# Kernel tuning notes

Measured on AMD Instinct MI355X. Metric: run time of the kernel, lower is better.

The kernel has to match this reference:

```python
"""Interleaved hybrid backbone for a diffusion / flow-matching generator over latent tokens.

Layer i uses token mixer (i mod 2): 0 = bidirectional Conformer convolution module,
1 = bidirectional multi-scale retention (RetNet, chunkwise-recurrent form). Every layer is
followed by a dense SwiGLU FFN. All sub-layers are pre-RMSNorm with adaLN modulation
(shift, scale, gate from SiLU(c) for latent tokens, SiLU(c_ctx) for context tokens) and plain
residual adds; one final RMSNorm on the latent stream.

The context sequence is an un-noised prefix of the same trunk (same weights). Context tokens
read only context tokens; latent tokens read all context tokens and all latent tokens:
  * convolution module: context and latent are two separate sequences (zero padding each);
  * retention: one context scan per direction, and each latent scan starts from its own
    direction's final context state.

Inputs:  x (BATCH, SEQ, D_MODEL), c (BATCH, D_MODEL), ctx (BATCH, CTX_LEN, D_MODEL),
         c_ctx (D_MODEL,), plus per-layer parameters stacked along a leading layer axis.
Output:  latent stream (BATCH, SEQ, D_MODEL).
"""
import jax, jax.numpy as jnp
from jax import lax

D_MODEL = 1024
BATCH = 1
SEQ = 16384
DEPTH = 4

CTX_LEN = 256
GRID_W = 64
N_MIXERS = 2
CONV_KERNEL = 31
CONV_PAD = CONV_KERNEL // 2
RET_HEADS = 4
RET_DK = D_MODEL // RET_HEADS
RET_DV = 2 * RET_DK
RET_QK_W = RET_HEADS * RET_DK
RET_V_W = RET_HEADS * RET_DV
RET_IN_W = 2 * RET_QK_W + 3 * RET_V_W
RET_CHUNK = 128
ROPE_BASE = 10000.0
D_FF = -(-8 * D_MODEL // (3 * 256)) * 256
NORM_EPS = 1e-6
LN_EPS = 1e-5


def rms_norm(x, g):
    xf = x.astype(jnp.float32)
    y = xf * lax.rsqrt(jnp.mean(jnp.square(xf), axis=-1, keepdims=True) + NORM_EPS)
    return y.astype(x.dtype) * g


def layer_norm(x, g, b):
    xf = x.astype(jnp.float32)
    mu = jnp.mean(xf, axis=-1, keepdims=True)
    var = jnp.mean(jnp.square(xf - mu), axis=-1, keepdims=True)
    return ((xf - mu) * lax.rsqrt(var + LN_EPS)).astype(x.dtype) * g + b


def swiglu(h, w_in, w_out):
    gt, up = jnp.split(h @ w_in, 2, axis=-1)
    return (jax.nn.silu(gt) * up) @ w_out


def conv_module(h, pw1_w, pw1_b, dw_w, dw_b, ln_g, ln_b, pw2_w, pw2_b):
    """Conformer convolution module on one sequence h (B, T, D)."""
    a, gt = jnp.split(h @ pw1_w + pw1_b, 2, axis=-1)
    u = a * jax.nn.sigmoid(gt)
    u = lax.conv_general_dilated(
        u, dw_w[:, None, :].astype(u.dtype), window_strides=(1,),
        padding=[(CONV_PAD, CONV_PAD)], dimension_numbers=("NWC", "WIO", "NWC"),
        feature_group_count=D_MODEL) + dw_b
    u = jax.nn.silu(layer_norm(u, ln_g, ln_b))
    return u @ pw2_w + pw2_b


def axial_rope(n_rows):
    """2D axial rotary tables (T, RET_DK): first half of dims rotates by row, second by column."""
    row = jnp.repeat(jnp.arange(n_rows, dtype=jnp.float32), GRID_W)
    col = jnp.tile(jnp.arange(GRID_W, dtype=jnp.float32), n_rows)
    quarter = RET_DK // 4
    inv = ROPE_BASE ** (-jnp.arange(quarter, dtype=jnp.float32) / quarter)
    ar = row[:, None] * inv
    ac = col[:, None] * inv
    ang = jnp.concatenate([ar, ar, ac, ac], axis=-1)
    return jnp.cos(ang), jnp.sin(ang)


def apply_rope(t, cos, sin):
    r1, r2, c1, c2 = jnp.split(t, 4, axis=-1)
    rot = jnp.concatenate([-r2, r1, -c2, c1], axis=-1)
    return t * cos[None, :, None, :].astype(t.dtype) + rot * sin[None, :, None, :].astype(t.dtype)


def retention_scan(q, k, v, gamma, state0):
    """Chunkwise-recurrent retention. q, k: (B, H, T, DK); v: (B, H, T, DV); gamma: (H,);
    state0: (B, H, DK, DV) float32. Returns outputs (B, H, T, DV) float32 and final state."""
    b, h, t, _ = q.shape
    n = t // RET_CHUNK

    def chunks(a):
        return jnp.moveaxis(a.astype(jnp.float32).reshape(b, h, n, RET_CHUNK, a.shape[-1]), 2, 0)

    log_g = jnp.log(gamma.astype(jnp.float32))
    idx = jnp.arange(RET_CHUNK, dtype=jnp.float32)
    rel = idx[:, None] - idx[None, :]
    decay_intra = jnp.where(rel >= 0, jnp.exp(jnp.maximum(rel, 0.0)[None] * log_g[:, None, None]), 0.0)
    q_decay = jnp.exp((idx + 1.0)[None, :] * log_g[:, None])
    k_decay = jnp.exp((RET_CHUNK - 1.0 - idx)[None, :] * log_g[:, None])
    chunk_decay = jnp.exp(RET_CHUNK * log_g)[:, None, None]

    def step(state, qkv):
        qc, kc, vc = qkv
        scores = jnp.einsum('bhid,bhjd->bhij', qc, kc) * decay_intra
        out = (jnp.einsum('bhij,bhjv->bhiv', scores, vc)
               + jnp.einsum('bhid,bhdv->bhiv', qc, state) * q_decay[None, :, :, None])
        state = state * chunk_decay + jnp.einsum('bhjd,bhjv->bhdv', kc * k_decay[None, :, :, None], vc)
        return state, out

    state, out = lax.scan(step, state0, (chunks(q), chunks(k), chunks(v)))
    out = jnp.moveaxis(out, 0, 2).reshape(b, h, t, -1)
    return out, state


def head_norm(y):
    y = y * lax.rsqrt(jnp.mean(jnp.square(y), axis=-1, keepdims=True) + NORM_EPS)
    b, h, t, dv = y.shape
    return y.transpose(0, 2, 1, 3).reshape(b, t, h * dv)


def retention_mixer(h_lat, h_ctx, w_in, log2_eps, w_out, cos, sin, need_ctx_out):
    """Bidirectional multi-scale retention with context prefix state carry-over."""
    gamma = 1.0 - jnp.exp2(log2_eps.astype(jnp.float32))

    def project(h, rope):
        b, t, _ = h.shape
        q, k, v, gf, gb = jnp.split(
            h @ w_in, [RET_QK_W, 2 * RET_QK_W, 2 * RET_QK_W + RET_V_W, 2 * RET_QK_W + 2 * RET_V_W], axis=-1)
        q = q.reshape(b, t, RET_HEADS, RET_DK)
        k = k.reshape(b, t, RET_HEADS, RET_DK)
        if rope:
            q = apply_rope(q, cos, sin)
            k = apply_rope(k, cos, sin)
        k = k * (RET_DK ** -0.5)
        v = v.reshape(b, t, RET_HEADS, RET_DV)
        heads = lambda a: a.transpose(0, 2, 1, 3)
        return heads(q), heads(k), heads(v), gf, gb

    flip = lambda a: jnp.flip(a, axis=2)
    q_c, k_c, v_c, gf_c, gb_c = project(h_ctx, False)
    q_l, k_l, v_l, gf_l, gb_l = project(h_lat, True)
    zero = jnp.zeros((h_lat.shape[0], RET_HEADS, RET_DK, RET_DV), jnp.float32)

    yf_c, s_f = retention_scan(q_c, k_c, v_c, gamma[0], zero)
    yb_c, s_b = retention_scan(flip(q_c), flip(k_c), flip(v_c), gamma[1], zero)
    yf_l, _ = retention_scan(q_l, k_l, v_l, gamma[0], s_f)
    yb_l, _ = retention_scan(flip(q_l), flip(k_l), flip(v_l), gamma[1], s_b)

    def merge(yf, yb, gf, gb):
        y = jax.nn.silu(gf) * head_norm(yf).astype(gf.dtype) + jax.nn.silu(gb) * head_norm(yb).astype(gb.dtype)
        return y @ w_out

    out_lat = merge(yf_l, flip(yb_l), gf_l, gb_l)
    out_ctx = merge(yf_c, flip(yb_c), gf_c, gb_c) if need_ctx_out else None
    return out_lat, out_ctx


def setup_inputs(seed: int = 0) -> dict:
    key = jax.random.key(seed)
    ks = jax.random.split(key, 24)
    n_conv = (DEPTH + N_MIXERS - 1) // N_MIXERS
    n_ret = DEPTH // N_MIXERS
    nrm = lambda k, shape, fan_in, s=1.0: jax.random.normal(k, shape, jnp.float32) * (s * fan_in ** -0.5)
    gain = lambda k, shape: 1.0 + 0.02 * jax.random.normal(k, shape, jnp.float32)
    bias = lambda k, shape: 0.02 * jax.random.normal(k, shape, jnp.float32)
    log2_eps = (-5.0 - jnp.arange(RET_HEADS, dtype=jnp.float32))[None, None, :] \
        + 0.1 * jax.random.normal(ks[17], (n_ret, 2, RET_HEADS), jnp.float32)
    return {
        "x": jax.random.normal(ks[0], (BATCH, SEQ, D_MODEL), jnp.float32),
        "c": jax.random.normal(ks[1], (BATCH, D_MODEL), jnp.float32),
        "ctx": jax.random.normal(ks[2], (BATCH, CTX_LEN, D_MODEL), jnp.float32),
        "c_ctx": jax.random.normal(ks[3], (D_MODEL,), jnp.float32),
        "mod_w": nrm(ks[4], (DEPTH, D_MODEL, 6 * D_MODEL), D_MODEL, 0.5),
        "mod_b": bias(ks[5], (DEPTH, 6 * D_MODEL)),
        "norm1_g": gain(ks[6], (DEPTH, D_MODEL)),
        "norm2_g": gain(ks[7], (DEPTH, D_MODEL)),
        "conv_pw1_w": nrm(ks[8], (n_conv, D_MODEL, 2 * D_MODEL), D_MODEL),
        "conv_pw1_b": bias(ks[9], (n_conv, 2 * D_MODEL)),
        "conv_dw_w": nrm(ks[10], (n_conv, CONV_KERNEL, D_MODEL), CONV_KERNEL),
        "conv_dw_b": bias(ks[11], (n_conv, D_MODEL)),
        "conv_ln_g": gain(ks[12], (n_conv, D_MODEL)),
        "conv_ln_b": bias(ks[13], (n_conv, D_MODEL)),
        "conv_pw2_w": nrm(ks[14], (n_conv, D_MODEL, D_MODEL), D_MODEL),
        "conv_pw2_b": bias(ks[15], (n_conv, D_MODEL)),
        "ret_w_in": nrm(ks[16], (n_ret, D_MODEL, RET_IN_W), D_MODEL),
        "ret_log2_eps": log2_eps,
        "ret_w_out": nrm(ks[18], (n_ret, RET_V_W, D_MODEL), RET_V_W),
        "ffn_w_in": nrm(ks[19], (DEPTH, D_MODEL, 2 * D_FF), D_MODEL),
        "ffn_w_out": nrm(ks[20], (DEPTH, D_FF, D_MODEL), D_FF),
        "final_norm_g": gain(ks[21], (D_MODEL,)),
    }


def reference(x, c, ctx, c_ctx, mod_w, mod_b, norm1_g, norm2_g,
              conv_pw1_w, conv_pw1_b, conv_dw_w, conv_dw_b, conv_ln_g, conv_ln_b, conv_pw2_w, conv_pw2_b,
              ret_w_in, ret_log2_eps, ret_w_out, ffn_w_in, ffn_w_out, final_norm_g):
    n_tok = x.shape[1]
    ROWS = n_tok // GRID_W
    cos, sin = axial_rope(ROWS)
    silu_c = jax.nn.silu(c)[:, None, :]
    silu_cc = jax.nn.silu(c_ctx)
    ctx_s = ctx

    for i in range(DEPTH):
        last = i == DEPTH - 1
        j = i // N_MIXERS
        m_lat = jnp.split(silu_c @ mod_w[i] + mod_b[i], 6, axis=-1)
        m_ctx = jnp.split(silu_cc @ mod_w[i] + mod_b[i], 6, axis=-1)
        h_lat = rms_norm(x, norm1_g[i]) * (1 + m_lat[1]) + m_lat[0]

        if i % N_MIXERS == 0:
            conv_args = (conv_pw1_w[j], conv_pw1_b[j], conv_dw_w[j], conv_dw_b[j],
                         conv_ln_g[j], conv_ln_b[j], conv_pw2_w[j], conv_pw2_b[j])
            y_lat = conv_module(h_lat, *conv_args)
            if not last:
                h_ctx = rms_norm(ctx_s, norm1_g[i]) * (1 + m_ctx[1]) + m_ctx[0]
                y_ctx = conv_module(h_ctx, *conv_args)
        else:
            h_ctx = rms_norm(ctx_s, norm1_g[i]) * (1 + m_ctx[1]) + m_ctx[0]
            y_lat, y_ctx = retention_mixer(h_lat, h_ctx, ret_w_in[j], ret_log2_eps[j], ret_w_out[j],
                                           cos, sin, not last)

        x = x + m_lat[2] * y_lat
        x = x + m_lat[5] * swiglu(rms_norm(x, norm2_g[i]) * (1 + m_lat[4]) + m_lat[3], ffn_w_in[i], ffn_w_out[i])
        if not last:
            ctx_s = ctx_s + m_ctx[2] * y_ctx
            ctx_s = ctx_s + m_ctx[5] * swiglu(rms_norm(ctx_s, norm2_g[i]) * (1 + m_ctx[4]) + m_ctx[3],
                                              ffn_w_in[i], ffn_w_out[i])

    return rms_norm(x, final_norm_g)
```

## Files before the change

kernel.hip:

```cpp
#include <hip/hip_runtime.h>
#include <cstdio>
#include <cstdint>
#include <utility>

#ifndef ONE_LAUNCH
#define ONE_LAUNCH 1
#endif

typedef unsigned short bf16_t;
typedef short bf16x8 __attribute__((ext_vector_type(8)));
typedef float f32x4 __attribute__((ext_vector_type(4)));
typedef float f32x2 __attribute__((ext_vector_type(2)));
typedef unsigned u32x2 __attribute__((ext_vector_type(2)));
typedef unsigned u32x4 __attribute__((ext_vector_type(4)));
typedef __bf16 bf16x2_t __attribute__((ext_vector_type(2)));
typedef short s16x4 __attribute__((ext_vector_type(4)));
#define LAS __attribute__((address_space(3)))

constexpr int D = 1024, T = 16384, TC = 256, R = T + TC, NH = 4, DK = 256, DV = 512, QKW = 1024, VW = 2048, INW = 8192, DFF = 2816, FF2 = 5632, CK = 31, DEPTH = 4;
constexpr int NSLOT = 33;
constexpr float NORM_EPS = 1e-6f, LN_EPS = 1e-5f;

constexpr size_t MiB = 1u << 20, KiB = 1u << 10;
constexpr size_t WS_CTL = 0, CTL_ZERO_BYTES = 1 * MiB;
constexpr size_t WS_MODV = 1 * MiB;
constexpr size_t WS_S1 = 1 * MiB + 256 * KiB;
constexpr size_t WS_S2 = 1 * MiB + 320 * KiB;
constexpr size_t WS_CVA = 1 * MiB + 384 * KiB;
constexpr size_t WS_CVF = 1 * MiB + 640 * KiB;
constexpr size_t WS_TABC = 1 * MiB + 832 * KiB;
constexpr size_t WS_TABS = 1 * MiB + 912 * KiB;
constexpr size_t WS_STATS = 2 * MiB;
constexpr size_t WS_XCTX = 4 * MiB;
constexpr size_t WS_WA = 8 * MiB;
constexpr size_t WS_WA2 = 24 * MiB;
constexpr size_t WS_WF1 = 28 * MiB;
constexpr size_t WS_WF2 = 40 * MiB;
constexpr size_t WS_XS = 48 * MiB;
constexpr size_t WS_SCP = 48 * MiB;
constexpr size_t WS_BIG = 114 * MiB;
constexpr size_t WS_Q = WS_BIG, WS_K = WS_BIG + 33 * MiB, WS_VT = WS_BIG + 66 * MiB, WS_GF = WS_BIG + 131 * MiB, WS_GB = WS_BIG + 196 * MiB;
constexpr size_t WS_U = WS_BIG, WS_A2 = WS_BIG + 33 * MiB, WS_H = WS_BIG;
constexpr size_t WS_END = WS_BIG + 261 * MiB;
static_assert((size_t)R * 1024 * 2 <= 33 * MiB && (size_t)R * 2048 * 2 <= 65 * MiB && (size_t)R * DFF * 2 <= 131 * MiB, "map");
static_assert((size_t)NSLOT * 8 * 512 * 256 * 2 <= 66 * MiB, "scp");

constexpr int LDS_BYTES = 147456;

__device__ __forceinline__ unsigned pk2(float lo, float hi) { f32x2 v = {lo, hi}; bf16x2_t b = __builtin_convertvector(v, bf16x2_t); return __builtin_bit_cast(unsigned, b); }
__device__ __forceinline__ float bflo(unsigned u) { return __uint_as_float(u << 16); }
__device__ __forceinline__ float bfhi(unsigned u) { return __uint_as_float(u & 0xffff0000u); }
__device__ __forceinline__ float sigmf(float x) { return __builtin_amdgcn_rcpf(1.f + __builtin_amdgcn_exp2f(-1.4426950408889634f * x)); }
__device__ __forceinline__ float siluf(float x) { return x * sigmf(x); }
__device__ __forceinline__ float wave_sum63(float v) {
    v += __builtin_bit_cast(float, __builtin_amdgcn_update_dpp(0, __builtin_bit_cast(int, v), 0xB1, 0xF, 0xF, false));
    v += __builtin_bit_cast(float, __builtin_amdgcn_update_dpp(0, __builtin_bit_cast(int, v), 0x4E, 0xF, 0xF, false));
    v += __builtin_bit_cast(float, __builtin_amdgcn_update_dpp(0, __builtin_bit_cast(int, v), 0x141, 0xF, 0xF, false));
    v += __builtin_bit_cast(float, __builtin_amdgcn_update_dpp(0, __builtin_bit_cast(int, v), 0x140, 0xF, 0xF, false));
    v += __builtin_bit_cast(float, __builtin_amdgcn_update_dpp(0, __builtin_bit_cast(int, v), 0x142, 0xA, 0xF, false));
    v += __builtin_bit_cast(float, __builtin_amdgcn_update_dpp(0, __builtin_bit_cast(int, v), 0x143, 0xC, 0xF, false));
    return v;
}
__device__ __forceinline__ int perm_glu(int n, int H) { const int g = n >= H ? 16 : 0, oc = n >= H ? n - H : n; return 256 * (oc >> 7) + 128 * ((oc >> 2) & 1) + 32 * ((oc >> 5) & 3) + 4 * ((oc >> 3) & 3) + (oc & 3) + g; }
__device__ __forceinline__ int perm_win(int n) {
    if (n >= 4 * QKW) { const int c = n & 31; return (n & ~31) + 16 * ((c >> 2) & 1) + 4 * (c >> 3) + (c & 3); }
    if (n >= 2 * QKW) return n;
    const int part = n >> 10, hn = n & 1023, h = hn >> 8, d = hn & 255, quarter = d >> 6, idx = d & 63;
    const int Gp = (quarter >> 1) * 4 + (idx >> 4), i = (quarter & 1) * 16 + (idx & 15);
    return part * 1024 + h * 256 + 32 * Gp + i;
}
__device__ __forceinline__ int perm_any(int mode, int n, int H) { return mode == 0 ? n : (mode == 1 ? perm_glu(n, H) : perm_win(n)); }

struct Args { const float* in[22]; float* out; unsigned char* ws; int ph_lo, ph_hi; };

struct Ctx {
    LAS unsigned char* lds;
    int tid, lane, wave, G, bid;
    const float* const* in; float* out; unsigned char* ws;
};

__device__ __forceinline__ void relane(Ctx& C) {
    int wv = C.wave; asm volatile("" : "+s"(wv)); int ln = (int)__builtin_amdgcn_mbcnt_hi(~0u, __builtin_amdgcn_mbcnt_lo(~0u, 0u)); asm volatile("" : "+v"(ln));
    C.wave = wv; C.lane = ln; C.tid = wv * 64 + ln;
}
template <int VSILU>
__device__ __forceinline__ void gemv2_unit(Ctx& C, const float* W, int N, int n0, const float* v0, const float* v1, const float* bias, float* o0, float* o1, int pmode, int H) {
    LAS float* red = (LAS float*)C.lds;
    const int c4 = C.tid & 15, ks = C.tid >> 4;
    f32x4 a0 = {0.f, 0.f, 0.f, 0.f}, a1 = {0.f, 0.f, 0.f, 0.f};
#pragma unroll 8
    for (int i = 0; i < 32; ++i) {
        const int k = ks * 32 + i;
        const f32x4 w = *(const f32x4*)(W + (size_t)k * N + n0 + 4 * c4);
        float x0 = v0[k], x1 = v1[k];
        if (VSILU) { x0 = siluf(x0); x1 = siluf(x1); }
        a0 += w * x0; a1 += w * x1;
    }
#pragma unroll
    for (int e = 0; e < 4; ++e) { red[(ks * 2 + 0) * 64 + 4 * c4 + e] = a0[e]; red[(ks * 2 + 1) * 64 + 4 * c4 + e] = a1[e]; }
    __syncthreads();
    if (C.tid < 128) {
        const int s = C.tid >> 6, col = C.tid & 63; float sum = 0.f;
#pragma unroll 8
        for (int k2 = 0; k2 < 32; ++k2) sum += red[(k2 * 2 + s) * 64 + col];
        const int n = n0 + col; if (bias) sum += bias[n];
        (s ? o1 : o0)[perm_any(pmode, n, H)] = sum;
    }
    __syncthreads();
}

struct PrepItem { const float* W; bf16_t* WT; int K, N, pmode, H, k0, n0; };
__device__ __forceinline__ bool prep_decode(Ctx& C, int i, int part, int it, PrepItem& P) {
    const int j = i >> 1; const bool conv = (i & 1) == 0;
    const int I_A = (part & 1) ? (conv ? 16 * 64 : 16 * 256) : 0, I_A2 = (part & 4) ? (conv ? 16 * 32 : 32 * 32) : 0, I_F1 = (part & 2) ? 16 * 176 : 0, I_F2 = (part & 2) ? 44 * 32 : 0;
    if (it >= I_A + I_A2 + I_F1 + I_F2) return false;
    int r = it;
    if (r < I_A) { if (conv) { P.W = C.in[8] + (size_t)j * 1024 * 2048; P.K = 1024; P.N = 2048; P.pmode = 1; P.H = 1024; } else { P.W = C.in[16] + (size_t)j * 1024 * 8192; P.K = 1024; P.N = 8192; P.pmode = 2; P.H = 0; }
                   P.WT = (bf16_t*)(C.ws + WS_WA); }
    else if ((r -= I_A) < I_A2) { if (conv) { P.W = C.in[14] + (size_t)j * 1024 * 1024; P.K = 1024; } else { P.W = C.in[18] + (size_t)j * 2048 * 1024; P.K = 2048; }
                   P.N = 1024; P.pmode = 0; P.H = 0; P.WT = (bf16_t*)(C.ws + WS_WA2); }
    else if ((r -= I_A2) < I_F1) { P.W = C.in[19] + (size_t)i * 1024 * FF2; P.K = 1024; P.N = FF2; P.pmode = 1; P.H = DFF; P.WT = (bf16_t*)(C.ws + WS_WF1); }
    else { r -= I_F1; P.W = C.in[20] + (size_t)i * DFF * 1024; P.K = DFF; P.N = 1024; P.pmode = 0; P.H = 0; P.WT = (bf16_t*)(C.ws + WS_WF2); }
    const int nblk = P.N / 32; P.k0 = 64 * (r / nblk); P.n0 = 32 * (r % nblk);
    return true;
}
__device__ __forceinline__ void prep_layer(Ctx& C, int i, int part, int cu_lo) {
    if (C.bid < cu_lo) return;
    LAS float* scr = (LAS float*)(C.lds + C.wave * 16384);
    const int gw = (C.bid - cu_lo) * 8 + C.wave, NGW = (C.G - cu_lo) * 8, lane = C.lane;
    PrepItem P, Pn; f32x4 v[8], vn[8];
    bool have = prep_decode(C, i, part, gw, P);
    if (have) {
#pragma unroll
        for (int q = 0; q < 8; ++q) v[q] = *(const f32x4*)(P.W + (size_t)(P.k0 + 8 * q + (lane >> 3)) * P.N + P.n0 + 4 * (lane & 7));
    }
    for (int it = gw; have; it += NGW) {
        const bool havn = prep_decode(C, i, part, it + NGW, Pn);
        if (havn) {
#pragma unroll
            for (int q = 0; q < 8; ++q) vn[q] = *(const f32x4*)(Pn.W + (size_t)(Pn.k0 + 8 * q + (lane >> 3)) * Pn.N + Pn.n0 + 4 * (lane & 7));
        }
#pragma unroll
        for (int q = 0; q < 8; ++q) { LAS float* d = scr + (8 * q + (lane >> 3)) * 33 + 4 * (lane & 7); d[0] = v[q][0]; d[1] = v[q][1]; d[2] = v[q][2]; d[3] = v[q][3]; }
        asm volatile("s_waitcnt lgkmcnt(0)" ::: "memory");
        const int c = lane & 7;
#pragma unroll
        for (int jj = 0; jj < 4; ++jj) { const int n = (lane >> 3) + 8 * jj; const LAS float* sp = scr + (8 * c) * 33 + n;
            u32x4 o; o.x = pk2(sp[0 * 33], sp[1 * 33]); o.y = pk2(sp[2 * 33], sp[3 * 33]); o.z = pk2(sp[4 * 33], sp[5 * 33]); o.w = pk2(sp[6 * 33], sp[7 * 33]);
            *(u32x4*)(P.WT + (size_t)perm_any(P.pmode, P.n0 + n, P.H) * P.K + P.k0 + 8 * c) = o; }
        asm volatile("s_waitcnt lgkmcnt(0)" ::: "memory");
        P = Pn; have = havn;
#pragma unroll
        for (int q = 0; q < 8; ++q) v[q] = vn[q];
    }
}

__device__ __forceinline__ float row_rs(const float* stats, int row, int fq) {
    const f32x4 p = *(const f32x4*)(stats + (size_t)row * 16 + 4 * fq);
    float s = (p[0] + p[1]) + (p[2] + p[3]);
    s += __shfl_xor(s, 16); s += __shfl_xor(s, 32);
    return 1.0f / sqrtf(s * (1.0f / 1024.0f) + NORM_EPS);
}
struct EpiGLU {
    static constexpr bool STATS = false, NEEDRS = true, PAIR2 = true;
    unsigned char* ws; int cvoff  , cvstride  , outoff  , ldo, act;
    float* stats;
    __device__ __forceinline__ float row_begin(int row, int fq) const { return row_rs((const float*)(ws + WS_STATS), row, fq); }
    __device__ __forceinline__ float item(int row, int colp, f32x4 v0, f32x4 v1, float rs) const {
        const float* cv = (const float*)ws + cvoff + (row < T ? 0 : cvstride);
        const f32x4 ca = *(const f32x4*)(cv + colp), cg = *(const f32x4*)(cv + colp + 16);
        float o[4];
#pragma unroll
        for (int e = 0; e < 4; ++e) { const float a = rs * v0[e] + ca[e], g = rs * v1[e] + cg[e]; o[e] = act == 0 ? a * sigmf(g) : siluf(a) * g; }
        const int oc = 128 * (colp >> 8) + 32 * ((colp >> 5) & 3) + 8 * ((colp >> 2) & 3) + 4 * ((colp >> 7) & 1);
        u32x2 w; w.x = pk2(o[0], o[1]); w.y = pk2(o[2], o[3]);
        *(u32x2*)((bf16_t*)(ws + outoff) + (size_t)row * ldo + oc) = w;
        return 0.f;
    }
    __device__ __forceinline__ void item2(int row, int colp, f32x4 a0, f32x4 g0, f32x4 a1, f32x4 g1, float rs) const {
        const float* cv = (const float*)ws + cvoff + (row < T ? 0 : cvstride);
        const f32x4 ca0 = *(const f32x4*)(cv + colp), cg0 = *(const f32x4*)(cv + colp + 16), ca1 = *(const f32x4*)(cv + colp + 128), cg1 = *(const f32x4*)(cv + colp + 144);
        float o[8];
#pragma unroll
        for (int e = 0; e < 4; ++e) { const float a = rs * a0[e] + ca0[e], g = rs * g0[e] + cg0[e]; o[e] = act == 0 ? a * sigmf(g) : siluf(a) * g;
                                      const float b = rs * a1[e] + ca1[e], h = rs * g1[e] + cg1[e]; o[4 + e] = act == 0 ? b * sigmf(h) : siluf(b) * h; }
        const int oc = 128 * (colp >> 8) + 32 * ((colp >> 5) & 3) + 8 * ((colp >> 2) & 3);
        u32x4 w; w.x = pk2(o[0], o[1]); w.y = pk2(o[2], o[3]); w.z = pk2(o[4], o[5]); w.w = pk2(o[6], o[7]);
        *(u32x4*)((bf16_t*)(ws + outoff) + (size_t)row * ldo + oc) = w;
    }
};
struct EpiRes {
    static constexpr bool STATS = true, NEEDRS = false, PAIR2 = false;
    unsigned char* ws; float* xl; const float* xin  ; const float* cin  ; const float* bias;
    int mgoff  , snoff  ;
    float* stats;
    __device__ __forceinline__ float row_begin(int, int) const { return 1.f; }
    __device__ __forceinline__ float item(int row, int colp, f32x4 v0, f32x4 v1, float) const {
        const bool lat = row < T;
        float* xr = lat ? xl + (size_t)row * 1024 : (float*)(ws + WS_XCTX) + (size_t)(row - T) * 1024;
        const float* xi = lat ? xin + (size_t)row * 1024 : cin + (size_t)(row - T) * 1024;
        const float* mg = (const float*)ws + mgoff + (lat ? 0 : 6144); const float* sn = (const float*)ws + snoff + (lat ? 0 : 1024);
        bf16_t* xs = (bf16_t*)(ws + WS_XS);
        float ss = 0.f;
#pragma unroll
        for (int hlf = 0; hlf < 2; ++hlf) {
            const int c = colp + 16 * hlf; const f32x4 v = hlf ? v1 : v0;
            const f32x4 xo = *(const f32x4*)(xi + c), m4 = *(const f32x4*)(mg + c);
            f32x4 b4 = {0.f, 0.f, 0.f, 0.f}; if (bias) b4 = *(const f32x4*)(bias + c);
            const f32x4 xn = xo + m4 * (v + b4);
            *(f32x4*)(xr + c) = xn;
            ss += (xn[0] * xn[0] + xn[1] * xn[1]) + (xn[2] * xn[2] + xn[3] * xn[3]);
            if (snoff >= 0) { const f32x4 s4 = *(const f32x4*)(sn + c); u32x2 w; w.x = pk2(xn[0] * s4[0], xn[1] * s4[1]); w.y = pk2(xn[2] * s4[2], xn[3] * s4[3]);
                *(u32x2*)(xs + (size_t)row * 1024 + c) = w; }
        }
        return ss;
    }
};
struct EpiWin {
    static constexpr bool STATS = false, NEEDRS = true, PAIR2 = false;
    unsigned char* ws; int cvoff;
    float* stats;
    __device__ __forceinline__ float row_begin(int row, int fq) const { return row_rs((const float*)(ws + WS_STATS), row, fq); }
    __device__ __forceinline__ float item(int row, int colp, f32x4 v0, f32x4 v1, float rs) const {
        const float* cv = (const float*)ws + cvoff + (row < T ? 0 : 8192);
        const f32x4 c0 = *(const f32x4*)(cv + colp), c1 = *(const f32x4*)(cv + colp + 16);
        f32x4 a = v0 * rs + c0, b = v1 * rs + c1;
        if (colp < 2048) {
            if (row < T) {
                const int Gp = (colp >> 5) & 7, idx0 = 16 * (Gp & 3) + (colp & 15);
                const int ti = (Gp >> 2) ? 256 + (row & 63) : (row >> 6);
                const f32x4 cs = *(const f32x4*)((const float*)(ws + WS_TABC) + ti * 64 + idx0), sn = *(const f32x4*)((const float*)(ws + WS_TABS) + ti * 64 + idx0);
                const f32x4 o1 = a * cs - b * sn, o2 = b * cs + a * sn; a = o1; b = o2;
            }
            bf16_t* dst = (bf16_t*)(ws + WS_Q);
            if (colp >= 1024) { dst = (bf16_t*)(ws + WS_K); a = a * 0.0625f; b = b * 0.0625f; }
            const int cp = colp & 1023, c = (cp & ~31) + 2 * (cp & 31);
            u32x4 w; w.x = pk2(a[0], a[1]); w.y = pk2(a[2], a[3]); w.z = pk2(b[0], b[1]); w.w = pk2(b[2], b[3]); *(u32x4*)(dst + (size_t)row * 1024 + c) = w;
        } else if (colp < 4096) {
            const int c = colp - 2048;
            bf16_t* vt = (bf16_t*)(ws + WS_VT);
#pragma unroll
            for (int e = 0; e < 4; ++e) { vt[(size_t)(c + e) * R + row] = (bf16_t)(pk2(a[e], 0.f) & 0xffffu); vt[(size_t)(c + 16 + e) * R + row] = (bf16_t)(pk2(b[e], 0.f) & 0xffffu); }
        } else {
            bf16_t* dst = (bf16_t*)(ws + (colp < 6144 ? WS_GF : WS_GB)); const int cp = (colp - 4096) & 2047, c = (cp & ~31) + 2 * (cp & 31);
            u32x4 w; w.x = pk2(a[0], a[1]); w.y = pk2(a[2], a[3]); w.z = pk2(b[0], b[1]); w.w = pk2(b[2], b[3]); *(u32x4*)(dst + (size_t)row * 2048 + c) = w;
        }
        return 0.f;
    }
};

namespace pg8 {
#define PG8_LAS __attribute__((address_space(3)))
typedef unsigned short bf16_t;
typedef short bf16x8 __attribute__((ext_vector_type(8)));
typedef float f32x4 __attribute__((ext_vector_type(4)));
typedef unsigned u32x4 __attribute__((ext_vector_type(4)));
constexpr int BM = 256, BK = 64, HALF = 128, HTB = HALF * BK * 2  , STAGE_BYTES = 8 * HTB, NXCD = 8, WGM = 8;

__host__ __device__ __forceinline__ int lds_byte(int r, int c) { const int st = (r >> 4) * 2 + (c >> 5), rr = r & 15, cc = c & 31, ob = rr * 64 + cc * 2; return st * 1024 + (ob ^ (((ob >> 9) & 1) << 5)); }
__host__ __device__ __forceinline__ void stage_rc(int b, int& R, int& C) { const int st = b / 1024, sb = b % 1024, swz = sb ^ (((sb >> 9) & 1) << 5); R = (st >> 1) * 16 + swz / 64; C = (st & 1) * 32 + (swz % 64) / 2; }
__host__ __device__ __forceinline__ int perm32(int rho) { const int n = rho >> 4, i = rho & 15; return 8 * (i >> 2) + 4 * n + (i & 3); }

struct Unit { int pm, pn; };
struct Gemm { const bf16_t* A; const bf16_t* Bt; int M, N, K; };

struct StaticOrder {
    int nM, nN, nwg, G, c;
    __host__ __device__ void init(int M, int N, int G_, int c_) { nM = M / BM; nN = N / BM; nwg = nM * nN; G = G_; c = c_; }
    __host__ __device__ bool next(int i, Unit& u) const {
        const long L = (long)i * G + c; if (L >= nwg) return false;
        int wgid = (int)L; { const int q = nwg / NXCD, r = nwg % NXCD, xcd = wgid % NXCD, off = wgid / NXCD; wgid = (xcd < r ? xcd * (q + 1) : r * (q + 1) + (xcd - r) * q) + off; }
        const int nig = WGM * nN, gid = wgid / nig, fm = gid * WGM, gsz = (nM - fm) < WGM ? (nM - fm) : WGM;
        u.pm = fm + ((wgid % nig) % gsz); u.pn = (wgid % nig) / gsz; return true;
    }
    __device__ __forceinline__ void a_ready(const Unit&) const {}
    __device__ __forceinline__ void done(const Unit&) const {}
};

template <class Epi, class Sched, bool ALIGN_EPI = false, bool SP2 = false, bool SWAPMMA = false>
__device__ __forceinline__ void gemm_phase(PG8_LAS unsigned char* lds, const Gemm g, const Sched& S, const Epi& E) {
    int tid = threadIdx.x; asm volatile("" : "+v"(tid));
    const int wid = __builtin_amdgcn_readfirstlane(tid >> 6), lane = tid & 63, wr = wid >> 2, wc = wid & 3, fr = lane & 15, fq = lane >> 4;
    const int K = g.K, nt = K / BK;
    unsigned voffA[2], voffB[2];
#pragma unroll
    for (int i = 0; i < 2; ++i) { int R, C; stage_rc(tid * 16 + i * 8192, R, C); const int Rb = Epi::PERM ? ((R & ~31) + perm32(R & 31)) : R;
        voffA[i] = (unsigned)(R * K + C) * 2u; voffB[i] = (unsigned)(Rb * K + C) * 2u; }
    const size_t kstep = (size_t)(BK * 2);
    const size_t hstep = (size_t)HALF * K * 2;
    const size_t tstep = 2 * hstep;
    const unsigned ldsw = (unsigned)wid * 1024u;
    const int aoff = lds_byte(wr * 64 + fr, fq * 8), boff = lds_byte(wc * 32 + fr, fq * 8);
#define PG8_SA(b, h) (((b) * 2 + (h)) * HTB)
#define PG8_SB(b, h) ((4 + (b) * 2 + (h)) * HTB)
#define PG8_STAGE(bufoff, gbase, voff) do { _Pragma("unroll") for (int _i = 0; _i < 2; ++_i) \
        __builtin_amdgcn_global_load_lds((const unsigned*)((const char*)(gbase) + (voff)[_i]), (PG8_LAS unsigned*)(lds + (bufoff) + ldsw + _i * 8192), 16, 0, 0); } while (0)
#define PG8_LDA(dst, b, h) do { _Pragma("unroll") for (int m = 0; m < 4; ++m) _Pragma("unroll") for (int k = 0; k < 2; ++k) dst[m][k] = *(const PG8_LAS bf16x8*)(lds + PG8_SA(b, h) + aoff + m * 2048 + k * 1024); } while (0)
#define PG8_LDB(dst, b, h) do { _Pragma("unroll") for (int n = 0; n < 2; ++n) _Pragma("unroll") for (int k = 0; k < 2; ++k) dst[n][k] = *(const PG8_LAS bf16x8*)(lds + PG8_SB(b, h) + boff + n * 2048 + k * 1024); } while (0)
#define PG8_MMA(ai, bj, At, Bt) do { __builtin_amdgcn_s_setprio(1); _Pragma("unroll") for (int m = 0; m < 4; ++m) _Pragma("unroll") for (int n = 0; n < 2; ++n) _Pragma("unroll") for (int k = 0; k < 2; ++k) \
        acc[ai][bj][m][n] = SWAPMMA ? __builtin_amdgcn_mfma_f32_16x16x32_bf16(At[m][k], Bt[n][k], acc[ai][bj][m][n], 0, 0, 0) : __builtin_amdgcn_mfma_f32_16x16x32_bf16(Bt[n][k], At[m][k], acc[ai][bj][m][n], 0, 0, 0); __builtin_amdgcn_s_setprio(0); } while (0)
#define PG8_WAIT_V(n) asm volatile("s_waitcnt vmcnt(" #n ")" ::: "memory")
#define PG8_WAIT_L(n) asm volatile("s_waitcnt lgkmcnt(" #n ")" ::: "memory")
#define PG8_BAR __builtin_amdgcn_s_barrier()
#define PG8_SCHED __builtin_amdgcn_sched_barrier(0)
    Unit cur, nxt; int ui = 0;
    if (!S.next(0, cur)) return;
    f32x4 acc[2][2][4][2];
#pragma unroll
    for (int a = 0; a < 2; ++a)
#pragma unroll
        for (int b = 0; b < 2; ++b)
#pragma unroll
            for (int m = 0; m < 4; ++m)
#pragma unroll
                for (int n = 0; n < 2; ++n) acc[a][b][m][n] = (f32x4){0.f, 0.f, 0.f, 0.f};
    bf16x8 At[4][2], B0[2][2], B1[2][2];
    const char* cA = (const char*)g.A + (size_t)cur.pm * tstep; const char* cB = (const char*)g.Bt + (size_t)cur.pn * tstep;
    S.a_ready(cur);
    if constexpr (SP2) {
        PG8_STAGE(PG8_SB(0, 0), cB, voffB); PG8_STAGE(PG8_SB(0, 1), cB + hstep, voffB); PG8_STAGE(PG8_SA(0, 0), cA, voffA); PG8_STAGE(PG8_SA(0, 1), cA + hstep, voffA);
        if (wr == 1) PG8_BAR;
        PG8_WAIT_V(2); PG8_BAR;
        PG8_STAGE(PG8_SB(1, 0), cB + kstep, voffB); PG8_STAGE(PG8_SA(1, 0), cA + kstep, voffA); PG8_STAGE(PG8_SB(1, 1), cB + hstep + kstep, voffB);
        PG8_WAIT_V(6); PG8_BAR;
    } else {
        PG8_STAGE(PG8_SB(0, 0), cB, voffB); PG8_STAGE(PG8_SA(0, 0), cA, voffA); PG8_STAGE(PG8_SB(0, 1), cB + hstep, voffB); PG8_STAGE(PG8_SA(0, 1), cA + hstep, voffA);
        if (wr == 1) PG8_BAR;
        PG8_WAIT_V(4); PG8_BAR;
        PG8_STAGE(PG8_SB(1, 0), cB + kstep, voffB); PG8_STAGE(PG8_SA(1, 0), cA + kstep, voffA); PG8_STAGE(PG8_SB(1, 1), cB + hstep + kstep, voffB);
        PG8_WAIT_V(6); PG8_BAR;
    }
    for (;;) {
        const bool has_next = S.next(ui + 1, nxt);
        const char* nA = has_next ? (const char*)g.A + (size_t)nxt.pm * tstep : cA; const char* nB = has_next ? (const char*)g.Bt + (size_t)nxt.pn * tstep : cB;
        for (int t = 0; t < nt; t += 2) {
            const bool last = (t == nt - 2);
            const char* a1 = cA + (size_t)(t + 1) * kstep;
            const char* a2 = last ? nA : cA + (size_t)(t + 2) * kstep; const char* b2 = last ? nB : cB + (size_t)(t + 2) * kstep;
            const char* a3 = a2 + kstep; const char* b3 = b2 + kstep;
            if (last && has_next) S.a_ready(nxt);
            if constexpr (SP2) {
            PG8_LDB(B0, 0, 0); PG8_LDB(B1, 0, 1); PG8_SCHED; PG8_LDA(At, 0, 0); PG8_STAGE(PG8_SA(1, 1), a1 + hstep, voffA);
            PG8_WAIT_V(8); PG8_WAIT_L(0); PG8_BAR; PG8_MMA(0, 0, At, B0); PG8_MMA(0, 1, At, B1); PG8_BAR; PG8_SCHED;
            PG8_LDA(At, 0, 1); PG8_STAGE(PG8_SB(0, 0), b2, voffB); PG8_STAGE(PG8_SB(0, 1), b2 + hstep, voffB); PG8_STAGE(PG8_SA(0, 0), a2, voffA);
            PG8_WAIT_V(8); PG8_WAIT_L(0); PG8_BAR; PG8_MMA(1, 0, At, B0); PG8_MMA(1, 1, At, B1); PG8_BAR; PG8_SCHED;
            PG8_LDB(B0, 1, 0); PG8_LDB(B1, 1, 1); PG8_SCHED; PG8_LDA(At, 1, 0); PG8_STAGE(PG8_SA(0, 1), a2 + hstep, voffA);
            PG8_WAIT_V(8); PG8_WAIT_L(0); PG8_BAR; PG8_MMA(0, 0, At, B0); PG8_MMA(0, 1, At, B1); PG8_BAR; PG8_SCHED;
            PG8_LDA(At, 1, 1); PG8_STAGE(PG8_SB(1, 0), b3, voffB); PG8_STAGE(PG8_SB(1, 1), b3 + hstep, voffB); PG8_STAGE(PG8_SA(1, 0), a3, voffA);
            PG8_WAIT_V(8); PG8_WAIT_L(0); PG8_BAR; PG8_MMA(1, 0, At, B0); PG8_MMA(1, 1, At, B1); PG8_BAR; PG8_SCHED;
            } else {
            PG8_LDB(B0, 0, 0); PG8_SCHED; PG8_LDA(At, 0, 0); PG8_STAGE(PG8_SA(1, 1), a1 + hstep, voffA);
            PG8_WAIT_L(8); PG8_BAR; PG8_WAIT_L(0); PG8_MMA(0, 0, At, B0); PG8_BAR; PG8_SCHED;
            PG8_LDB(B1, 0, 1); PG8_STAGE(PG8_SB(0, 0), b2, voffB);
            PG8_BAR; PG8_WAIT_L(0); PG8_MMA(0, 1, At, B1); PG8_BAR;
            PG8_LDA(At, 0, 1); PG8_STAGE(PG8_SA(0, 0), a2, voffA);
            PG8_BAR; PG8_WAIT_L(0); PG8_MMA(1, 0, At, B0); PG8_BAR; PG8_SCHED;
            PG8_STAGE(PG8_SB(0, 1), b2 + hstep, voffB);
            PG8_WAIT_V(6); PG8_BAR; PG8_MMA(1, 1, At, B1); PG8_BAR;
            PG8_LDB(B0, 1, 0); PG8_SCHED; PG8_LDA(At, 1, 0); PG8_STAGE(PG8_SA(0, 1), a2 + hstep, voffA);
            PG8_WAIT_L(8); PG8_BAR; PG8_WAIT_L(0); PG8_MMA(0, 0, At, B0); PG8_BAR; PG8_SCHED;
            PG8_LDB(B1, 1, 1); PG8_STAGE(PG8_SB(1, 0), b3, voffB);
            PG8_BAR; PG8_WAIT_L(0); PG8_MMA(0, 1, At, B1); PG8_BAR;
            PG8_LDA(At, 1, 1); PG8_STAGE(PG8_SA(1, 0), a3, voffA);
            PG8_BAR; PG8_WAIT_L(0); PG8_MMA(1, 0, At, B0); PG8_BAR; PG8_SCHED;
            PG8_STAGE(PG8_SB(1, 1), b3 + hstep, voffB);
            PG8_WAIT_V(6); PG8_BAR; PG8_MMA(1, 1, At, B1); PG8_BAR;
            }
        }
        if constexpr (ALIGN_EPI) { if (wr == 0) PG8_BAR; }
        if constexpr (!Epi::AFTER_DRAIN) { E(acc, cur, wr, wc, fr, fq); S.done(cur); }
        if (!has_next) break;
#pragma unroll
        for (int a = 0; a < 2; ++a)
#pragma unroll
            for (int b = 0; b < 2; ++b)
#pragma unroll
                for (int m = 0; m < 4; ++m)
#pragma unroll
                    for (int n = 0; n < 2; ++n) acc[a][b][m][n] = (f32x4){0.f, 0.f, 0.f, 0.f};
        cur = nxt; cA = nA; cB = nB; ++ui;
        if constexpr (ALIGN_EPI) { if (wr == 1) PG8_BAR; }
    }
    PG8_WAIT_V(0);
    if constexpr (!ALIGN_EPI) { if (wr == 0) PG8_BAR; }
    PG8_BAR;
    if constexpr (Epi::AFTER_DRAIN) { E.fused(acc, cur, wr, wc, fr, fq, lds, wid, lane); S.done(cur); }
#undef PG8_SA
#undef PG8_SB
#undef PG8_STAGE
#undef PG8_LDA
#undef PG8_LDB
#undef PG8_MMA
#undef PG8_WAIT_V
#undef PG8_WAIT_L
#undef PG8_BAR
#undef PG8_SCHED
}
}

template <class E0> struct EpiAdapt {
    static constexpr bool PERM = false, AFTER_DRAIN = false;
    E0 e; int col_base;
    __device__ __forceinline__ void operator()(const pg8::f32x4 (&acc)[2][2][4][2], const pg8::Unit& u, int wr, int wc, int fr, int fq) const {
#pragma unroll
        for (int ai = 0; ai < 2; ++ai)
#pragma unroll
            for (int m = 0; m < 4; ++m) {
                const int row = u.pm * 256 + ai * 128 + wr * 64 + m * 16 + fr;
                const float rs = e.row_begin(row, fq);
                float ss = 0.f;
                if constexpr (E0::PAIR2) e.item2(row, col_base + u.pn * 256 + wc * 32 + 4 * fq, acc[ai][0][m][0], acc[ai][0][m][1], acc[ai][1][m][0], acc[ai][1][m][1], rs);
                else {
#pragma unroll
                    for (int bj = 0; bj < 2; ++bj) ss += e.item(row, col_base + u.pn * 256 + bj * 128 + wc * 32 + 4 * fq, acc[ai][bj][m][0], acc[ai][bj][m][1], rs);
                }
                if constexpr (E0::STATS) { ss += __shfl_xor(ss, 16); ss += __shfl_xor(ss, 32); if (fq == 0) e.stats[(size_t)row * 16 + (col_base >> 6) + u.pn * 4 + wc] = ss; }
            }
    }
};
struct EpiResBig {
    static constexpr bool PERM = false, AFTER_DRAIN = false;
    EpiRes e;
    __device__ __forceinline__ void operator()(const pg8::f32x4 (&acc)[2][2][4][2], const pg8::Unit& u, int wr, int wc, int fr, int fq) const {
        const float* mg = (const float*)e.ws + e.mgoff; const float* sn = (const float*)e.ws + e.snoff;
        bf16_t* xs = (bf16_t*)(e.ws + WS_XS);
        const int colb = u.pn * 256 + wc * 32 + 4 * fq;
#pragma unroll
        for (int ai = 0; ai < 2; ++ai) {
            const int rowb = u.pm * 256 + ai * 128 + wr * 64 + fr;
            f32x4 xo[4][2][2];
#pragma unroll
            for (int m = 0; m < 4; ++m)
#pragma unroll
                for (int bj = 0; bj < 2; ++bj)
#pragma unroll
                    for (int hl = 0; hl < 2; ++hl) xo[m][bj][hl] = *(const f32x4*)(e.xin + (size_t)(rowb + 16 * m) * 1024 + colb + 128 * bj + 16 * hl);
#pragma unroll
            for (int m = 0; m < 4; ++m) {
                const int row = rowb + 16 * m; float ss = 0.f;
#pragma unroll
                for (int bj = 0; bj < 2; ++bj)
#pragma unroll
                    for (int hl = 0; hl < 2; ++hl) {
                        const int c = colb + 128 * bj + 16 * hl;
                        const f32x4 m4 = *(const f32x4*)(mg + c);
                        f32x4 b4 = {0.f, 0.f, 0.f, 0.f}; if (e.bias) b4 = *(const f32x4*)(e.bias + c);
                        const f32x4 xn = xo[m][bj][hl] + m4 * (acc[ai][bj][m][hl] + b4);
                        *(f32x4*)(e.xl + (size_t)row * 1024 + c) = xn;
                        ss += (xn[0] * xn[0] + xn[1] * xn[1]) + (xn[2] * xn[2] + xn[3] * xn[3]);
                        if (e.snoff >= 0) { const f32x4 s4 = *(const f32x4*)(sn + c); u32x2 w; w.x = pk2(xn[0] * s4[0], xn[1] * s4[1]); w.y = pk2(xn[2] * s4[2], xn[3] * s4[3]);
                            *(u32x2*)(xs + (size_t)row * 1024 + c) = w; }
                    }
                ss += __shfl_xor(ss, 16); ss += __shfl_xor(ss, 32); if (fq == 0) e.stats[(size_t)row * 16 + u.pn * 4 + wc] = ss;
            }
        }
    }
};
struct EpiVt {
    static constexpr bool PERM = false, AFTER_DRAIN = false;
    unsigned char* ws; int cvoff;
    __device__ __forceinline__ void operator()(const pg8::f32x4 (&acc)[2][2][4][2], const pg8::Unit& u, int wr, int wc, int fr, int fq) const {
        bf16_t* vt = (bf16_t*)(ws + WS_VT);
#pragma unroll
        for (int ai = 0; ai < 2; ++ai)
#pragma unroll
            for (int m = 0; m < 4; ++m) {
                const int rowb = u.pm * 256 + ai * 128 + wr * 64 + m * 16;
                const float rsl = row_rs((const float*)(ws + WS_STATS), rowb + fr, fq);
                float rsv[4];
#pragma unroll
                for (int e = 0; e < 4; ++e) rsv[e] = __shfl(rsl, 4 * fq + e);
                const float* cv = (const float*)ws + cvoff + (rowb < T ? 0 : 8192);
#pragma unroll
                for (int bj = 0; bj < 2; ++bj)
#pragma unroll
                    for (int n = 0; n < 2; ++n) {
                        const int col = 2048 + u.pn * 256 + bj * 128 + wc * 32 + 16 * n + fr;
                        const float c0 = cv[col]; const pg8::f32x4 a = acc[ai][bj][m][n];
                        u32x2 w; w.x = pk2(a[0] * rsv[0] + c0, a[1] * rsv[1] + c0); w.y = pk2(a[2] * rsv[2] + c0, a[3] * rsv[3] + c0);
                        *(u32x2*)(vt + (size_t)(col - 2048) * R + rowb + 4 * fq) = w;
                    }
            }
    }
};
template <class Epi>
__device__ __forceinline__ void sgemm_small(Ctx& C, const bf16_t* A, const bf16_t* Bt, int row_lo, int Mrows, int N, int K, const Epi& E, int n_lo, int n_hi) {
    const int w = C.wave, fr = C.lane & 15, fq = C.lane >> 4;
    const int nM = Mrows / 16, nN = n_hi - n_lo, nU = nM * nN, K8 = K >> 3;
    LAS f32x4* xch = (LAS f32x4*)C.lds;
    LAS float* sx = (LAS float*)(C.lds + 131072 + 1024);
    for (int u = (C.G - 1 - C.bid); u < nU; u += C.G) {
        const int un = n_lo + u / nM, um = u % nM;
        const int row0 = row_lo + 16 * um, col0 = 256 * un;
        f32x4 acc[16];
#pragma unroll
        for (int t = 0; t < 16; ++t) acc[t] = (f32x4){0.f, 0.f, 0.f, 0.f};
        const bf16_t* ap = A + (size_t)(row0 + fr) * K + w * K8 + 8 * fq;
        const bf16_t* bp = Bt + (size_t)(col0 + fr) * K + w * K8 + 8 * fq;
#pragma unroll 1
        for (int k0 = 0; k0 < K8; k0 += 32) {
            const bf16x8 af = *(const bf16x8*)(ap + k0);
            bf16x8 bf[16];
#pragma unroll
            for (int t = 0; t < 16; ++t) bf[t] = *(const bf16x8*)(bp + (size_t)(16 * t) * K + k0);
#pragma unroll
            for (int t = 0; t < 16; ++t) acc[t] = __builtin_amdgcn_mfma_f32_16x16x32_bf16(bf[t], af, acc[t], 0, 0, 0);
        }
#pragma unroll
        for (int t = 0; t < 16; ++t) xch[(w * 16 + t) * 64 + C.lane] = acc[t];
        __syncthreads();
        const int wc = w >> 1, bj = w & 1, t0 = 8 * bj + 2 * wc;
        f32x4 v0 = {0.f, 0.f, 0.f, 0.f}, v1 = v0;
#pragma unroll
        for (int q = 0; q < 8; ++q) { v0 += xch[(q * 16 + t0) * 64 + C.lane]; v1 += xch[(q * 16 + t0 + 1) * 64 + C.lane]; }
        const int row = row0 + fr;
        const float rs = E.row_begin(row, fq);
        float ss = E.item(row, col0 + 128 * bj + 32 * wc + 4 * fq, v0, v1, rs);
        if constexpr (Epi::STATS) {
            ss += __shfl_xor(ss, 16); ss += __shfl_xor(ss, 32);
            if (fq == 0) sx[fr * 8 + w] = ss;
            __syncthreads();
            if (fq == 0 && bj == 0) E.stats[(size_t)row * 16 + un * 4 + wc] = sx[fr * 8 + w] + sx[fr * 8 + w + 1];
        }
        __syncthreads();
    }
}
template <class E0>
__device__ __forceinline__ void gemm_both(Ctx& C, const bf16_t* A, const bf16_t* Bt, int Mbig, int N, int K, const E0& E, int ctx_n_lo, int ctx_n_hi, int nb_lo = 0, int nb_hi = -1) {
    if (nb_hi < 0) nb_hi = N / 256;
    { pg8::Gemm g{A, Bt + (size_t)nb_lo * 256 * K, Mbig, (nb_hi - nb_lo) * 256, K}; pg8::StaticOrder S; S.init(Mbig, (nb_hi - nb_lo) * 256, C.G, C.bid); EpiAdapt<E0> EA{E, nb_lo * 256};
      pg8::gemm_phase<EpiAdapt<E0>, pg8::StaticOrder, true, true>(C.lds, g, S, EA); }
    if (Mbig < R && ctx_n_hi > ctx_n_lo) { __syncthreads(); relane(C); sgemm_small(C, A, Bt, T, R - T, N, K, E, ctx_n_lo, ctx_n_hi); }
}
__device__ __forceinline__ void dwconv_phase(Ctx& C, int j) {
    const bf16_t* U = (const bf16_t*)(C.ws + WS_U); bf16_t* A2 = (bf16_t*)(C.ws + WS_A2);
    const float* dww = C.in[10] + (size_t)j * CK * 1024; const float* dwb = C.in[11] + j * 1024; const float* lng = C.in[12] + j * 1024; const float* lnb = C.in[13] + j * 1024;
    constexpr int TT = 33, NR = TT + 30;
    LAS unsigned char* tile = C.lds; LAS float* part = (LAS float*)(C.lds + NR * 2048);
    const int tid = C.tid;
    constexpr int NUL = (T + TT - 1) / TT, NUC = (TC + TT - 1) / TT;
    f32x2 wt[CK];
#pragma unroll
    for (int jt = 0; jt < CK; ++jt) wt[jt] = *(const f32x2*)(dww + jt * 1024 + 2 * tid);
    const f32x2 b2 = *(const f32x2*)(dwb + 2 * tid), g2 = *(const f32x2*)(lng + 2 * tid), bb2 = *(const f32x2*)(lnb + 2 * tid);
    for (int u = C.bid; u < NUL + NUC; u += C.G) {
        const bool lat = u < NUL; const int base = lat ? 0 : T, n = lat ? T : TC, t0 = TT * (lat ? u : u - NUL);
        const int nv = (n - t0) < TT ? (n - t0) : TT;
        for (int idx = tid; idx < NR * 128; idx += 512) {
            const int rr = idx >> 7, ch = idx & 127, tt = t0 - 15 + rr;
            u32x4 v = {0u, 0u, 0u, 0u};
            if (tt >= 0 && tt < n) v = *(const u32x4*)(U + (size_t)(base + tt) * 1024 + ch * 8);
            *(LAS u32x4*)(tile + rr * 2048 + ch * 16) = v;
        }
        __syncthreads();
        f32x2 o[TT];
#pragma unroll
        for (int t = 0; t < TT; ++t) o[t] = b2;
#pragma unroll
        for (int hb = 0; hb < 3; ++hb) {
            f32x2 xw[41];
#pragma unroll
            for (int r = 0; r < 41; ++r) { const unsigned uu = *(const LAS unsigned*)(tile + (11 * hb + r) * 2048 + tid * 4); xw[r] = (f32x2){bflo(uu), bfhi(uu)}; }
#pragma unroll
            for (int t = 0; t < 11; ++t)
#pragma unroll
                for (int jt = 0; jt < CK; ++jt) o[11 * hb + t] += wt[jt] * xw[t + jt];
        }
#pragma unroll
        for (int t = 0; t < TT; ++t) {
            const float s = wave_sum63(o[t].x + o[t].y), q = wave_sum63(o[t].x * o[t].x + o[t].y * o[t].y);
            if (C.lane == 63) { part[(t * 8 + C.wave) * 2] = s; part[(t * 8 + C.wave) * 2 + 1] = q; }
        }
        __syncthreads();
#pragma unroll
        for (int t = 0; t < TT; ++t) {
            float s = 0.f, q = 0.f;
#pragma unroll
            for (int w = 0; w < 8; ++w) { s += part[(t * 8 + w) * 2]; q += part[(t * 8 + w) * 2 + 1]; }
            const float mean = s * (1.f / 1024.f), var = q * (1.f / 1024.f) - mean * mean, rstd = 1.0f / sqrtf(var + LN_EPS);
            const float y0 = (o[t].x - mean) * rstd * g2.x + bb2.x, y1 = (o[t].y - mean) * rstd * g2.y + bb2.y;
            if (t < nv) *(unsigned*)(A2 + (size_t)(base + t0 + t) * 1024 + 2 * tid) = pk2(siluf(y0), siluf(y1));
        }
        __syncthreads();
    }
}

__device__ __forceinline__ void ugemm_phase(Ctx& C, int j) {
    const bf16_t* Kb = (const bf16_t*)(C.ws + WS_K); const bf16_t* Vt = (const bf16_t*)(C.ws + WS_VT); bf16_t* Scp = (bf16_t*)(C.ws + WS_SCP);
    constexpr int SLOT = 32768;
    const int fr = C.lane & 15, fq = C.lane >> 4, w = C.wave, lane = C.lane;
    const int wm = w >> 1, wn = w & 1;
    const unsigned lds0 = (unsigned)(size_t)C.lds;
    for (int it0 = 0; it0 < 3; ++it0) {
        int set, sub;
        if (it0 < 2) { if (C.bid >= 256) break; const int x = C.bid & 7, ii = C.bid >> 3; set = it0 * 64 + x * 8 + (ii >> 2); sub = ii & 3; }
        else { const int k = C.G - 1 - C.bid; if (k >= 16) break; set = 128 + (k >> 2); sub = k & 3; }
        const int slot = set >> 2, h = set & 3, dir = sub >> 1, dvh = sub & 1;
        const int ntok = slot < 32 ? 512 : 256, tokb = slot < 32 ? 512 * slot : T, nst = ntok / 32;
        const float gam = 1.0f - exp2f(C.in[17][(j * 2 + dir) * 4 + h]); const float L = log2f(gam);
        unsigned ksrc[2], vsrc[2];
#pragma unroll
        for (int p = 0; p < 2; ++p) {
            const int kr = 2 * (2 * w + p) + (lane >> 5), kpos = lane & 31, kc = kpos ^ ((((kr & 3) | (((kr >> 3) & 1) << 2))) << 1);
            ksrc[p] = (unsigned)((tokb + kr) * 1024 + h * 256 + 8 * kc);
            const int vr = 16 * (2 * w + p) + (lane >> 2), vpos = lane & 3, vc = vpos ^ ((4 - ((vr >> 2) & 3)) & 3);
            vsrc[p] = (unsigned)((h * 512 + 256 * dvh + vr) * R + tokb + 8 * vc);
        }
#define UG_DMA(st) do { const int s_ = (st) < nst ? (st) : nst - 1; LAS unsigned char* sl_ = C.lds + ((st) & 3) * SLOT + (2 * w) * 1024; \
        _Pragma("unroll") for (int p = 0; p < 2; ++p) { \
            __builtin_amdgcn_global_load_lds((const unsigned*)(Kb + (ksrc[p] + (unsigned)(32 * s_ * 1024))), (LAS unsigned*)(sl_ + p * 1024), 16, 0, 0); \
            __builtin_amdgcn_global_load_lds((const unsigned*)(Vt + (vsrc[p] + (unsigned)(32 * s_))), (LAS unsigned*)(sl_ + 16384 + p * 1024), 16, 0, 0); } } while (0)
        const int trq = fr >> 2, trp = fr & 3;
        const int row0 = 8 * fq + trq;
        const unsigned a0 = (unsigned)(row0 * 512 + (((8 * wm + (trp >> 1)) ^ ((((row0 & 3) | (((row0 >> 3) & 1) << 2))) << 1)) << 4) + 8 * (trp & 1));
        const unsigned boff0 = (unsigned)(16384 + (128 * wn + fr) * 64 + ((fq ^ ((4 - ((fr >> 2) & 3)) & 3)) << 4));
        float kd[8];
#pragma unroll
        for (int e = 0; e < 8; ++e) { const int tl = 8 * fq + e; kd[e] = exp2f(L * (float)(dir == 0 ? 31 - tl : tl)); }
        f32x4 acc[4][8];
#pragma unroll
        for (int mt = 0; mt < 4; ++mt)
#pragma unroll
            for (int nt = 0; nt < 8; ++nt) acc[mt][nt] = (f32x4){0.f, 0.f, 0.f, 0.f};
        __syncthreads();
        UG_DMA(0); UG_DMA(1); UG_DMA(2);
#pragma unroll 1
        for (int st = 0; st < nst; ++st) {
            asm volatile("s_waitcnt vmcnt(8)" ::: "memory");
            __builtin_amdgcn_s_barrier(); asm volatile("" ::: "memory");
            UG_DMA(st + 3);
            const float sf = exp2f(L * (float)(dir == 0 ? ntok - 32 - 32 * st : 32 * st));
            const unsigned sl = lds0 + (unsigned)((st & 3) * SLOT);
            u32x2 alo[4], ahi[4]; u32x4 bfv[4];
#pragma unroll
            for (int mt = 0; mt < 4; ++mt) {
                const unsigned aa = sl + (a0 ^ (unsigned)(mt << 5));
                asm volatile("ds_read_b64_tr_b16 %0, %1" : "=v"(alo[mt]) : "v"(aa));
                asm volatile("ds_read_b64_tr_b16 %0, %1 offset:2048" : "=v"(ahi[mt]) : "v"(aa));
            }
            const unsigned ba = sl + boff0;
#pragma unroll
            for (int nt = 0; nt < 4; ++nt) asm volatile("ds_read_b128 %0, %1 offset:%c2" : "=v"(bfv[nt]) : "v"(ba), "i"(nt * 1024));
            asm volatile("s_waitcnt lgkmcnt(0)" : "+v"(alo[0]), "+v"(alo[1]), "+v"(alo[2]), "+v"(alo[3]), "+v"(ahi[0]), "+v"(ahi[1]), "+v"(ahi[2]), "+v"(ahi[3]) :: "memory");
            asm volatile("" : "+v"(bfv[0]), "+v"(bfv[1]), "+v"(bfv[2]), "+v"(bfv[3]));
            __builtin_amdgcn_sched_barrier(0);
            bf16x8 af[4];
#pragma unroll
            for (int mt = 0; mt < 4; ++mt) {
                u32x4 pk;
                pk.x = pk2(bflo(alo[mt].x) * (kd[0] * sf), bfhi(alo[mt].x) * (kd[1] * sf));
                pk.y = pk2(bflo(alo[mt].y) * (kd[2] * sf), bfhi(alo[mt].y) * (kd[3] * sf));
                pk.z = pk2(bflo(ahi[mt].x) * (kd[4] * sf), bfhi(ahi[mt].x) * (kd[5] * sf));
                pk.w = pk2(bflo(ahi[mt].y) * (kd[6] * sf), bfhi(ahi[mt].y) * (kd[7] * sf));
                af[mt] = __builtin_bit_cast(bf16x8, pk);
            }
#pragma unroll
            for (int mt = 0; mt < 4; ++mt)
#pragma unroll
                for (int nt = 0; nt < 4; ++nt) acc[mt][nt] = __builtin_amdgcn_mfma_f32_16x16x32_bf16(af[mt], __builtin_bit_cast(bf16x8, bfv[nt]), acc[mt][nt], 0, 0, 0);
            __builtin_amdgcn_sched_barrier(0);
#pragma unroll
            for (int nt = 0; nt < 4; ++nt) asm volatile("ds_read_b128 %0, %1 offset:%c2" : "=v"(bfv[nt]) : "v"(ba), "i"((nt + 4) * 1024));
            asm volatile("s_waitcnt lgkmcnt(0)" : "+v"(bfv[0]), "+v"(bfv[1]), "+v"(bfv[2]), "+v"(bfv[3]) :: "memory");
            __builtin_amdgcn_sched_barrier(0);
#pragma unroll
            for (int mt = 0; mt < 4; ++mt)
#pragma unroll
                for (int nt = 0; nt < 4; ++nt) acc[mt][nt + 4] = __builtin_amdgcn_mfma_f32_16x16x32_bf16(af[mt], __builtin_bit_cast(bf16x8, bfv[nt]), acc[mt][nt + 4], 0, 0, 0);
        }
        asm volatile("s_waitcnt vmcnt(0)" ::: "memory");
        bf16_t* sp = Scp + ((size_t)((slot * 4 + h) * 2 + dir) * 512) * 256;
#pragma unroll
        for (int nt = 0; nt < 8; ++nt) {
            bf16_t* rowp = sp + (size_t)(256 * dvh + 128 * wn + 16 * nt + fr) * 256 + 64 * wm + 4 * fq;
#pragma unroll
            for (int mt = 0; mt < 4; ++mt) { u32x2 wv; wv.x = pk2(acc[mt][nt][0], acc[mt][nt][1]); wv.y = pk2(acc[mt][nt][2], acc[mt][nt][3]); *(u32x2*)(rowp + 16 * mt) = wv; }
        }
        __syncthreads();
#undef UG_DMA
    }
}
__device__ __forceinline__ void prefix_phase(Ctx& C, int j) {
    bf16_t* Scp = (bf16_t*)(C.ws + WS_SCP);
    constexpr size_t SSTR = (size_t)8 * 512 * 256;
    for (int idx = C.bid * 512 + C.tid; idx < 8 * 512 * 32; idx += C.G * 512) {
        const int hd = idx >> 14, h = hd >> 1, dir = hd & 1;
        const float gam = 1.0f - exp2f(C.in[17][(j * 2 + dir) * 4 + h]); const float cdec = exp2f(log2f(gam) * 512.f);
        bf16_t* p = Scp + (size_t)idx * 8;
        const u32x4 raw = *(const u32x4*)(p + 32 * SSTR);
        float s[8] = {bflo(raw.x), bfhi(raw.x), bflo(raw.y), bfhi(raw.y), bflo(raw.z), bfhi(raw.z), bflo(raw.w), bfhi(raw.w)};
        *(u32x4*)(p + 32 * SSTR) = (u32x4){0u, 0u, 0u, 0u};
#pragma unroll 1
        for (int qb = 0; qb < 4; ++qb) {
            u32x4 u[8];
#pragma unroll
            for (int q = 0; q < 8; ++q) { const int g = dir == 0 ? 8 * qb + q : 31 - (8 * qb + q); u[q] = *(const u32x4*)(p + (size_t)g * SSTR); }
#pragma unroll
            for (int q = 0; q < 8; ++q) {
                const int g = dir == 0 ? 8 * qb + q : 31 - (8 * qb + q);
                u32x4 o; o.x = pk2(s[0], s[1]); o.y = pk2(s[2], s[3]); o.z = pk2(s[4], s[5]); o.w = pk2(s[6], s[7]);
                *(u32x4*)(p + (size_t)g * SSTR) = o;
                s[0] = s[0] * cdec + bflo(u[q].x); s[1] = s[1] * cdec + bfhi(u[q].x); s[2] = s[2] * cdec + bflo(u[q].y); s[3] = s[3] * cdec + bfhi(u[q].y);
                s[4] = s[4] * cdec + bflo(u[q].z); s[5] = s[5] * cdec + bfhi(u[q].z); s[6] = s[6] * cdec + bflo(u[q].w); s[7] = s[7] * cdec + bfhi(u[q].w);
            }
        }
    }
}

template <int MT, int PV = 0>
__device__ __forceinline__ void readout_units(Ctx& C, int j) {
    const bf16_t* Q = (const bf16_t*)(C.ws + WS_Q); const bf16_t* Kb = (const bf16_t*)(C.ws + WS_K); const bf16_t* Vt = (const bf16_t*)(C.ws + WS_VT);
    const bf16_t* Scp = (const bf16_t*)(C.ws + WS_SCP); bf16_t* GF = (bf16_t*)(C.ws + WS_GF); const bf16_t* GB = (const bf16_t*)(C.ws + WS_GB);
    constexpr int QP = 264, PP = 136;
    constexpr int NROW = 16 * MT;
    LAS bf16_t* Qs = (LAS bf16_t*)C.lds;
    LAS bf16_t* P = (LAS bf16_t*)(C.lds + NROW * QP * 2);
    LAS float* red = (LAS float*)(C.lds + NROW * QP * 2 + NROW * PP * 2);
    const int w = C.wave, tid = C.tid;
    const int nunits = MT == 8 ? 512 : 32;
    for (int u0 = (MT == 8 ? C.bid : C.G - 1 - C.bid); u0 < nunits; u0 += C.G) {
        int h, b, sb = 0;
        if (MT != 8) { h = u0 & 3; sb = (u0 >> 2) & 3; b = 128 + (u0 >> 4); }
        else if (C.G == 256) { const int r = u0 >> 8, x = u0 & 7, idx = (u0 & 255) >> 3, grp = r * 64 + x * 8 + (idx >> 2); h = grp & 3; b = (grp >> 2) * 4 + (idx & 3); }
        else { h = u0 & 3; b = u0 >> 2; }
        const bool lat = b < 128; const int base = lat ? 0 : T, nb = lat ? 128 : 2, bl = lat ? b : b - 128;
        const int g = bl >> 2, slot = lat ? g : 32;
        const int gend = (4 * (g + 1) < nb ? 4 * (g + 1) : nb);
        const int i0 = base + 128 * bl + NROW * sb, il0 = 128 * bl + NROW * sb;
#pragma unroll
        for (int i = 0; i < MT; ++i) { const int c = tid + 512 * i, row = c >> 5, ch = c & 31;
            *(LAS u32x4*)(Qs + row * QP + 8 * ch) = *(const u32x4*)(Q + (size_t)(i0 + row) * 1024 + h * 256 + 8 * ch); }
        __syncthreads();
#pragma unroll 1
        for (int dir = 0; dir < 2; ++dir) {
            int lane_o = C.lane; asm volatile("" : "+v"(lane_o));
            const int fr = lane_o & 15, fq = lane_o >> 4;
            const float gam = 1.0f - exp2f(C.in[17][(j * 2 + dir) * 4 + h]); const float L = log2f(gam);
            f32x4 acc[MT][4];
#pragma unroll
            for (int mt = 0; mt < MT; ++mt)
#pragma unroll
                for (int nt = 0; nt < 4; ++nt) acc[mt][nt] = (f32x4){0.f, 0.f, 0.f, 0.f};
            const int kb_lo = dir == 0 ? 4 * g : bl, kb_hi = dir == 0 ? bl : gend - 1;
            const bf16_t* sb = Scp + ((size_t)((slot * 4 + h) * 2 + dir) * 512) * 256 + (size_t)(64 * w + 16 * (fr >> 2) + (fr & 3)) * 256 + 8 * fq;
#pragma unroll 1
            for (int kq = 0; kq < (PV == 5 ? 0 : 4); ++kq) {
                bf16x8 sf[2][4];
#pragma unroll
                for (int k2 = 0; k2 < 2; ++k2)
#pragma unroll
                    for (int nt = 0; nt < 4; ++nt) sf[k2][nt] = *(const bf16x8*)(sb + (size_t)(4 * nt) * 256 + 32 * (2 * kq + k2));
#pragma unroll
                for (int k2 = 0; k2 < 2; ++k2)
#pragma unroll
                    for (int mt = 0; mt < MT; ++mt) { const bf16x8 qf = *(const LAS bf16x8*)(Qs + (16 * mt + fr) * QP + 32 * (2 * kq + k2) + 8 * fq);
#pragma unroll
                        for (int nt = 0; nt < 4; ++nt) acc[mt][nt] = __builtin_amdgcn_mfma_f32_16x16x32_bf16(sf[k2][nt], qf, acc[mt][nt], 0, 0, 0); }
            }
#pragma unroll
            for (int mt = 0; mt < MT; ++mt) {
                const int il = il0 + 16 * mt + fr;
                const int ex = dir == 0 ? il - 512 * g + 1 : gend * 128 - il;
                const float qd = __builtin_amdgcn_exp2f(L * (float)ex);
#pragma unroll
                for (int nt = 0; nt < 4; ++nt) acc[mt][nt] = acc[mt][nt] * qd;
            }
#pragma unroll 1
            for (int kb = kb_lo; kb <= ((PV == 2 || PV == 5) ? kb_lo - 1 : kb_hi); ++kb) {
                const int j0 = base + 128 * kb;
                {
                    bf16x8 kf[8];
                    const bf16_t* k1 = Kb + (size_t)(j0 + 16 * w + fr) * 1024 + h * 256 + 8 * fq;
#pragma unroll
                    for (int ks = 0; ks < 8; ++ks) kf[ks] = *(const bf16x8*)(k1 + 32 * ks);
                    f32x4 sc[MT];
#pragma unroll
                    for (int mt = 0; mt < MT; ++mt) sc[mt] = (f32x4){0.f, 0.f, 0.f, 0.f};
#pragma unroll
                    for (int ks = 0; ks < 8; ++ks) {
#pragma unroll
                        for (int mt = 0; mt < MT; ++mt) { const bf16x8 qf = *(const LAS bf16x8*)(Qs + (16 * mt + fr) * QP + 32 * ks + 8 * fq);
                            sc[mt] = __builtin_amdgcn_mfma_f32_16x16x32_bf16(kf[ks], qf, sc[mt], 0, 0, 0); }
                        __builtin_amdgcn_sched_barrier(0);
                    }
#pragma unroll
                    for (int mt = 0; mt < MT; ++mt) {
                        const int il = il0 + 16 * mt + fr;
                        float p[4];
#pragma unroll
                        for (int e = 0; e < 4; ++e) { const int jl = 128 * kb + 16 * w + 4 * fq + e; const int rel = dir == 0 ? il - jl : jl - il;
                            p[e] = rel >= 0 ? sc[mt][e] * __builtin_amdgcn_exp2f(L * (float)rel) : 0.f; }
                        u32x2 wv; wv.x = pk2(p[0], p[1]); wv.y = pk2(p[2], p[3]);
                        *(LAS u32x2*)(P + (16 * mt + fr) * PP + 16 * w + 4 * fq) = wv;
                    }
                }
                __syncthreads();
                const bf16_t* vb = Vt + (size_t)(h * 512 + 64 * w + 16 * (fr >> 2) + (fr & 3)) * R + j0 + 8 * fq;
#pragma unroll 1
                for (int kh2 = 0; kh2 < 2; ++kh2) {
                    bf16x8 vf[2][4];
#pragma unroll
                    for (int k2 = 0; k2 < 2; ++k2)
#pragma unroll
                        for (int nt = 0; nt < 4; ++nt) vf[k2][nt] = *(const bf16x8*)(vb + (size_t)(4 * nt) * R + 32 * (2 * kh2 + k2));
#pragma unroll
                    for (int k2 = 0; k2 < 2; ++k2)
#pragma unroll
                        for (int mt = 0; mt < MT; ++mt) { const bf16x8 pf = *(const LAS bf16x8*)(P + (16 * mt + fr) * PP + 32 * (2 * kh2 + k2) + 8 * fq);
#pragma unroll
                            for (int nt = 0; nt < 4; ++nt) acc[mt][nt] = __builtin_amdgcn_mfma_f32_16x16x32_bf16(vf[k2][nt], pf, acc[mt][nt], 0, 0, 0); }
                }
                __syncthreads();
            }
#pragma unroll
            for (int mt = 0; mt < MT; ++mt) {
                float ss = 0.f;
#pragma unroll
                for (int nt = 0; nt < 4; ++nt) ss += (acc[mt][nt][0] * acc[mt][nt][0] + acc[mt][nt][1] * acc[mt][nt][1]) + (acc[mt][nt][2] * acc[mt][nt][2] + acc[mt][nt][3] * acc[mt][nt][3]);
                ss += __shfl_xor(ss, 16); ss += __shfl_xor(ss, 32);
                if (fq == 0) red[(16 * mt + fr) * 8 + w] = ss;
            }
            const size_t off0 = (size_t)(i0 + fr) * 2048 + h * 512 + 64 * w + 16 * fq;
            u32x4 gld[MT][2];
#pragma unroll
            for (int mt = 0; mt < MT; ++mt)
#pragma unroll
                for (int np = 0; np < 2; ++np) gld[mt][np] = *(const u32x4*)((dir == 0 ? (const bf16_t*)GF : GB) + off0 + (size_t)(16 * mt) * 2048 + 8 * np);
            __syncthreads();
#pragma unroll
            for (int mt = 0; mt < MT; ++mt) {
                float tot = 0.f;
#pragma unroll
                for (int w2 = 0; w2 < 8; ++w2) tot += red[(16 * mt + fr) * 8 + w2];
                const float rn = 1.0f / sqrtf(tot * (1.f / 512.f) + NORM_EPS);
#pragma unroll
                for (int np = 0; np < 2; ++np) {
                    const u32x4 g4 = gld[mt][np];
                    acc[mt][2 * np][0] *= siluf(bflo(g4.x)) * rn; acc[mt][2 * np][1] *= siluf(bfhi(g4.x)) * rn;
                    acc[mt][2 * np][2] *= siluf(bflo(g4.y)) * rn; acc[mt][2 * np][3] *= siluf(bfhi(g4.y)) * rn;
                    acc[mt][2 * np + 1][0] *= siluf(bflo(g4.z)) * rn; acc[mt][2 * np + 1][1] *= siluf(bfhi(g4.z)) * rn;
                    acc[mt][2 * np + 1][2] *= siluf(bflo(g4.w)) * rn; acc[mt][2 * np + 1][3] *= siluf(bfhi(g4.w)) * rn;
                }
            }
            if (dir == 1) {
#pragma unroll
                for (int mt = 0; mt < MT; ++mt)
#pragma unroll
                    for (int np = 0; np < 2; ++np) gld[mt][np] = *(const u32x4*)(GF + off0 + (size_t)(16 * mt) * 2048 + 8 * np);
#pragma unroll
                for (int mt = 0; mt < MT; ++mt)
#pragma unroll
                    for (int np = 0; np < 2; ++np) { const u32x4 yp = gld[mt][np];
                        acc[mt][2 * np][0] += bflo(yp.x); acc[mt][2 * np][1] += bfhi(yp.x); acc[mt][2 * np][2] += bflo(yp.y); acc[mt][2 * np][3] += bfhi(yp.y);
                        acc[mt][2 * np + 1][0] += bflo(yp.z); acc[mt][2 * np + 1][1] += bfhi(yp.z); acc[mt][2 * np + 1][2] += bflo(yp.w); acc[mt][2 * np + 1][3] += bfhi(yp.w); }
            }
            if (PV != 4) {
#pragma unroll
                for (int mt = 0; mt < MT; ++mt)
#pragma unroll
                    for (int np = 0; np < 2; ++np) { u32x4 wv; wv.x = pk2(acc[mt][2 * np][0], acc[mt][2 * np][1]); wv.y = pk2(acc[mt][2 * np][2], acc[mt][2 * np][3]);
                        wv.z = pk2(acc[mt][2 * np + 1][0], acc[mt][2 * np + 1][1]); wv.w = pk2(acc[mt][2 * np + 1][2], acc[mt][2 * np + 1][3]);
                        *(u32x4*)(GF + off0 + (size_t)(16 * mt) * 2048 + 8 * np) = wv; }
            }
        }
        __syncthreads();
    }
}

template <int PV = 0>
__device__ __forceinline__ void readout_phase(Ctx& C, int j, bool skip_ctx) {
    readout_units<8, PV>(C, j);
    if (!skip_ctx) { __syncthreads(); readout_units<2, PV>(C, j); }
}

__device__ __forceinline__ void phase_p0(Ctx& C) {
    float* modv = (float*)(C.ws + WS_MODV);
    for (int u = C.bid; u < 384; u += C.G) {
        const int i = u / 96, nbk = u % 96;
        gemv2_unit<1>(C, C.in[4] + (size_t)i * 1024 * 6144, 6144, 64 * nbk, C.in[1], C.in[3], C.in[5] + i * 6144, modv + (i * 2 + 0) * 6144, modv + (i * 2 + 1) * 6144, 0, 0);
    }
    float* tabc = (float*)(C.ws + WS_TABC); float* tabs = (float*)(C.ws + WS_TABS);
    for (int idx = C.bid * 512 + C.tid; idx < 320 * 64; idx += C.G * 512) {
        const int ti = idx >> 6, i = idx & 63; const float pos = (float)(ti < 256 ? ti : ti - 256);
        const float inv = exp2f(-(float)i * (13.287712379549449f / 64.0f)); const float ang = pos * inv;
        tabc[idx] = __cosf(ang); tabs[idx] = __sinf(ang);
    }
}
__device__ __forceinline__ void phase_p1(Ctx& C) {
    const float* modv = (const float*)(C.ws + WS_MODV);
    float* s1 = (float*)(C.ws + WS_S1); float* s2 = (float*)(C.ws + WS_S2);
    for (int idx = C.bid * 512 + C.tid; idx < 8192; idx += C.G * 512) {
        const int i = idx >> 11, s = (idx >> 10) & 1, k = idx & 1023;
        s1[idx] = C.in[6][i * 1024 + k] * (1.f + modv[(i * 2 + s) * 6144 + 1024 + k]);
        s2[idx] = C.in[7][i * 1024 + k] * (1.f + modv[(i * 2 + s) * 6144 + 4096 + k]);
    }
    float* cvA = (float*)(C.ws + WS_CVA); float* cvF = (float*)(C.ws + WS_CVF);
    for (int u = C.bid; u < 672; u += C.G) {
        if (u < 320) {
            int i, nbk; if (u < 32) { i = 0; nbk = u; } else if (u < 160) { i = 1; nbk = u - 32; } else if (u < 192) { i = 2; nbk = u - 160; } else { i = 3; nbk = u - 192; }
            const int j = i >> 1; const float* v0 = modv + (i * 2 + 0) * 6144; const float* v1 = modv + (i * 2 + 1) * 6144;
            if ((i & 1) == 0) gemv2_unit<0>(C, C.in[8] + (size_t)j * 1024 * 2048, 2048, 64 * nbk, v0, v1, C.in[9] + j * 2048, cvA + (i * 2) * 8192, cvA + (i * 2 + 1) * 8192, 1, 1024);
            else gemv2_unit<0>(C, C.in[16] + (size_t)j * 1024 * 8192, 8192, 64 * nbk, v0, v1, nullptr, cvA + (i * 2) * 8192, cvA + (i * 2 + 1) * 8192, 2, 0);
        } else {
            const int i = (u - 320) / 88, nbk = (u - 320) % 88;
            const float* v0 = modv + (i * 2 + 0) * 6144 + 3072; const float* v1 = modv + (i * 2 + 1) * 6144 + 3072;
            gemv2_unit<0>(C, C.in[19] + (size_t)i * 1024 * FF2, FF2, 64 * nbk, v0, v1, nullptr, cvF + (i * 2) * FF2, cvF + (i * 2 + 1) * FF2, 1, DFF);
        }
    }
    bf16_t* xs = (bf16_t*)(C.ws + WS_XS); float* stats = (float*)(C.ws + WS_STATS); float* xctx = (float*)(C.ws + WS_XCTX);
    for (int row = C.bid * 8 + C.wave; row < R; row += C.G * 8) {
        const bool lat = row < T; const int s = lat ? 0 : 1;
        const float* src = lat ? C.in[0] + (size_t)row * 1024 : C.in[2] + (size_t)(row - T) * 1024;
        float ss = 0.f;
#pragma unroll
        for (int jj = 0; jj < 4; ++jj) {
            const int k = 4 * C.lane + 256 * jj;
            const f32x4 v = *(const f32x4*)(src + k);
            ss += (v[0] * v[0] + v[1] * v[1]) + (v[2] * v[2] + v[3] * v[3]);
            const f32x4 g = *(const f32x4*)(C.in[6] + k), m = *(const f32x4*)(modv + s * 6144 + 1024 + k);
            u32x2 w; w.x = pk2(v[0] * g[0] * (1.f + m[0]), v[1] * g[1] * (1.f + m[1])); w.y = pk2(v[2] * g[2] * (1.f + m[2]), v[3] * g[3] * (1.f + m[3]));
            *(u32x2*)(xs + (size_t)row * 1024 + k) = w;
        }
#pragma unroll
        for (int off = 1; off < 64; off <<= 1) ss += __shfl_xor(ss, off);
        if (C.lane < 16) stats[(size_t)row * 16 + C.lane] = C.lane == 0 ? ss : 0.f;
    }
    prep_layer(C, 0, 7, 0);
}
__device__ __forceinline__ void phase_final(Ctx& C) {
    const float* stats = (const float*)(C.ws + WS_STATS);
    for (int row = C.bid * 8 + C.wave; row < T; row += C.G * 8) {
        float s = C.lane < 16 ? stats[(size_t)row * 16 + C.lane] : 0.f;
#pragma unroll
        for (int off = 1; off < 64; off <<= 1) s += __shfl_xor(s, off);
        const float r = 1.0f / sqrtf(s * (1.f / 1024.f) + NORM_EPS);
        float* xr = C.out + (size_t)row * 1024;
#pragma unroll
        for (int jj = 0; jj < 4; ++jj) { const int k = 4 * C.lane + 256 * jj; const f32x4 v = *(const f32x4*)(xr + k), g = *(const f32x4*)(C.in[21] + k); *(f32x4*)(xr + k) = v * r * g; }
    }
}

constexpr int NPHASE = 31;
template <int SK  >
__device__ __forceinline__ void run_phase(Ctx& C, int ph) {
    const int i = (ph - 2) / 7, sub = (ph - 2) % 7, j = i >> 1; const bool conv = (i & 1) == 0;
    const bool last = i == DEPTH - 1;
    float* stats = (float*)(C.ws + WS_STATS);
    const bf16_t* xs = (const bf16_t*)(C.ws + WS_XS);
    constexpr int F_MODV = (int)(WS_MODV / 4), F_S1 = (int)(WS_S1 / 4), F_S2 = (int)(WS_S2 / 4), F_CVA = (int)(WS_CVA / 4), F_CVF = (int)(WS_CVF / 4);
    if constexpr (SK == 0 || SK == 1) {
        if constexpr (SK == 0) { EpiGLU E{C.ws, F_CVA + (i * 2) * 8192, 8192, (int)WS_U, 1024, 0, stats}; gemm_both(C, xs, (const bf16_t*)(C.ws + WS_WA), T, 2048, 1024, E, 0, 8); }
        else {
            EpiWin E{C.ws, F_CVA + (i * 2) * 8192, stats};
            const bf16_t* WA = (const bf16_t*)(C.ws + WS_WA);
            gemm_both(C, xs, WA, T, 8192, 1024, E, 0, 0, 0, 8);
            { pg8::Gemm g{xs, WA + (size_t)2048 * 1024, T, 2048, 1024}; pg8::StaticOrder S; S.init(T, 2048, C.G, C.bid); EpiVt EV{C.ws, F_CVA + (i * 2) * 8192};
              pg8::gemm_phase<EpiVt, pg8::StaticOrder, true, true, true>(C.lds, g, S, EV); }
            gemm_both(C, xs, WA, T, 8192, 1024, E, last ? 4 : 0, last ? 16 : 32, 16, 32);
        }
    } else if constexpr (SK == 2) {
        EpiGLU E{C.ws, F_CVF + (i * 2) * FF2, FF2, (int)WS_H, DFF, 1, stats}; gemm_both(C, xs, (const bf16_t*)(C.ws + WS_WF1), last ? T : R, FF2, 1024, E, 0, 0);
        if (!last) { __syncthreads(); relane(C); prep_layer(C, i + 1, 5, C.G == 256 ? 150 : 0); }
    } else {
        const bool f2 = sub == 6;
        const int mgoff = F_MODV + (i * 2) * 6144 + (f2 ? 5120 : 2048);
        const int snoff = f2 ? (last ? -1 : F_S1 + ((i + 1) * 2) * 1024) : F_S2 + (i * 2) * 1024;
        const float* bias = (!f2 && conv) ? C.in[15] + j * 1024 : nullptr;
        const bf16_t* A = (const bf16_t*)(C.ws + (f2 ? WS_H : (conv ? WS_A2 : WS_GF)));
        const bf16_t* Bt = (const bf16_t*)(C.ws + (f2 ? WS_WF2 : WS_WA2));
        const int K = f2 ? DFF : (conv ? 1024 : 2048);
        const bool first = (i == 0 && !f2);
        EpiRes E{C.ws, C.out, first ? C.in[0] : (const float*)C.out, first ? C.in[2] : (const float*)(C.ws + WS_XCTX), bias, mgoff, snoff, stats};
        { pg8::Gemm g{A, Bt, T, 1024, K}; pg8::StaticOrder S; S.init(T, 1024, C.G, C.bid); EpiResBig EB{E};
          pg8::gemm_phase<EpiResBig, pg8::StaticOrder, true, true>(C.lds, g, S, EB); }
        if (!last) { __syncthreads(); relane(C); sgemm_small(C, A, Bt, T, R - T, 1024, K, E, 0, 4); }
    }
}

#define XB_TMO      128
#define XB_XCNT(j)  (256  + 64 * (j))
#define XB_XSUB(j)  (1280 + 64 * (j))
#define XB_XGEN(j)  (2304 + 64 * (j))
#define XB_TOP      3328
#define XB_TOPGEN   3392
#define XCD_BAR_WORDS 3456
#define XB_SPIN_CAP (1u << 20)
__device__ __forceinline__ unsigned xb_ld(unsigned* p)              { return __hip_atomic_load(p, __ATOMIC_RELAXED, __HIP_MEMORY_SCOPE_AGENT); }
__device__ __forceinline__ unsigned xb_add(unsigned* p, unsigned v) { return __hip_atomic_fetch_add(p, v, __ATOMIC_RELAXED, __HIP_MEMORY_SCOPE_AGENT); }
__device__ __forceinline__ unsigned xb_xcc_id() { return (unsigned)__builtin_amdgcn_s_getreg((3 << 11) | 20) & 0xFu; }
#define XB_SPIN(cond, bar) do { unsigned _sp = 0; while (cond) { __builtin_amdgcn_s_sleep(1); \
    if ((++_sp & 255u) == 0u) { if (xb_ld(&(bar)[XB_TMO])) break; if (_sp > XB_SPIN_CAP) { atomicAdd(&(bar)[XB_TMO], 1u); break; } } } } while (0)
struct XcdBarrier { unsigned* bar; unsigned x; volatile LAS unsigned* st; };
__device__ __forceinline__ XcdBarrier xcd_barrier_post(unsigned* bar, volatile LAS unsigned* st) {
    XcdBarrier b; b.bar = bar; b.x = xb_xcc_id(); b.st = st;
    if (threadIdx.x == 0) (void)xb_add(&bar[XB_XCNT(b.x)], 1u);
    return b;
}
__device__ __forceinline__ void xcd_barrier_complete(unsigned* bar, unsigned x, unsigned& nloc, unsigned& nx) {
    const unsigned G = gridDim.x * gridDim.y * gridDim.z;
    unsigned sum, cnt, mine, sp = 0u;
    for (;;) {
        sum = 0u; cnt = 0u; mine = 0u;
#pragma unroll
        for (unsigned j = 0; j < 16; ++j) { const unsigned c = xb_ld(&bar[XB_XCNT(j)]); sum += c; cnt += (c > 0u) ? 1u : 0u; mine = (j == x) ? c : mine; }
        if (sum == G) break;
        __builtin_amdgcn_s_sleep(1);
        if ((++sp & 255u) == 0u) { if (xb_ld(&bar[XB_TMO])) break; if (sp > XB_SPIN_CAP) { atomicAdd(&bar[XB_TMO], 1u); break; } }
    }
    nloc = mine > 0u ? mine : 1u; nx = cnt > 0u ? cnt : 1u;
}
__device__ __forceinline__ void xcd_barrier(const XcdBarrier& b) {
    asm volatile("s_waitcnt vmcnt(0)" ::: "memory");
    __syncthreads();
    if (threadIdx.x == 0) {
        unsigned* bar = b.bar;
        __builtin_amdgcn_s_waitcnt(0);
        unsigned nloc = b.st[0], nx = b.st[1];
        if (nloc == 0u) { xcd_barrier_complete(bar, b.x, nloc, nx); b.st[0] = nloc; b.st[1] = nx; }
        const unsigned old = xb_add(&bar[XB_XSUB(b.x)], 1u);
        const unsigned gen = old / nloc;
        if (old + 1u == (gen + 1u) * nloc) {
            __builtin_amdgcn_fence(__ATOMIC_RELEASE, "agent");
            asm volatile("s_waitcnt vmcnt(0)" ::: "memory");
            const unsigned og = xb_add(&bar[XB_TOP], 1u);
            const unsigned tg = og / nx;
            if (og + 1u == (tg + 1u) * nx) xb_add(&bar[XB_TOPGEN], 1u);
            else XB_SPIN(xb_ld(&bar[XB_TOPGEN]) == tg, bar);
            __builtin_amdgcn_fence(__ATOMIC_ACQUIRE, "agent");
            xb_add(&bar[XB_XGEN(b.x)], 1u);
            asm volatile("s_waitcnt vmcnt(0)" ::: "memory");
        } else {
            XB_SPIN(xb_ld(&bar[XB_XGEN(b.x)]) == gen, bar);
            __builtin_amdgcn_fence(__ATOMIC_ACQUIRE, "agent");
            asm volatile("s_waitcnt vmcnt(0)" ::: "memory");
        }
    }
    __syncthreads();
}
constexpr int MISC_OFF = 131072 + 320;
constexpr int CW_BAR = 4096;

#ifndef PROBE_DUP
#define PROBE_DUP 0
#endif
#if ONE_LAUNCH
template <int PH> __device__ __forceinline__ void phase_body(Ctx& C) {
    constexpr int i = (PH - 2) / 7, sub = (PH - 2) % 7, j = i >> 1; constexpr bool conv = (i & 1) == 0;
    if (PH == 0) phase_p0(C);
    else if (PH == 1) phase_p1(C);
    else if (PH == 30) phase_final(C);
    else if (sub == 1) { if (i > 0) { prep_layer(C, i, 2, 0); __syncthreads(); } if (conv) dwconv_phase(C, j); else ugemm_phase(C, j); }
    else if (sub == 2) prefix_phase(C, j);
    else if (sub == 3) readout_phase(C, j, i == DEPTH - 1);
    else run_phase<(sub == 0 ? (conv ? 0 : 1) : (sub == 5 ? 2 : 3))>(C, PH);
}
template <int PH> __device__ __forceinline__ void one_phase(Ctx& C, const Args& args, const XcdBarrier& bar) {
    constexpr int i = (PH - 2) / 7, sub = (PH - 2) % 7; constexpr bool conv = (i & 1) == 0;
    if (PH >= 2 && PH < 30) { if ((sub == 2 || sub == 3) && conv) return; }
    if (PH > 0) xcd_barrier(bar);
    relane(C);
    phase_body<PH>(C);
    constexpr bool dup = ((PH >= 2 && PH < 30) && (((PROBE_DUP & 1) && (sub == 0 || sub == 5)) || ((PROBE_DUP & 2) && sub == 1 && !conv) || ((PROBE_DUP & 4) && sub == 1 && conv))) || ((PROBE_DUP & 16) && PH < 2);
    if constexpr (dup) { xcd_barrier(bar); phase_body<PH>(C); }
}
template <int... PHS> __device__ __forceinline__ void all_phases(Ctx& C, const Args& args, const XcdBarrier& bar, std::integer_sequence<int, PHS...>) { (one_phase<PHS>(C, args, bar), ...); }
__global__ void __launch_bounds__(512, 2) mega_kernel(Args args) {
    extern __shared__ __attribute__((aligned(16))) unsigned char lds_raw[];
    Ctx C;
    C.lds = (LAS unsigned char*)lds_raw; C.tid = threadIdx.x; C.lane = C.tid & 63; C.wave = __builtin_amdgcn_readfirstlane(C.tid >> 6); C.G = gridDim.x; C.bid = blockIdx.x;
    C.in = args.in; C.out = args.out; C.ws = args.ws;
    volatile LAS unsigned* MISC = (volatile LAS unsigned*)(C.lds + MISC_OFF);
    if (C.tid < 32) MISC[C.tid] = 0u;
    __syncthreads();
    XcdBarrier bar = xcd_barrier_post((unsigned*)(C.ws + WS_CTL) + CW_BAR, MISC + 8);
    all_phases(C, args, bar, std::make_integer_sequence<int, NPHASE>{});
}

#endif
#if !ONE_LAUNCH
template <int KIND>
__global__ void __launch_bounds__(512, 2) phase_kernel(Args args) {
    extern __shared__ __attribute__((aligned(16))) unsigned char lds_raw[];
    Ctx C;
    C.lds = (LAS unsigned char*)lds_raw; C.tid = threadIdx.x; C.lane = C.tid & 63; C.wave = __builtin_amdgcn_readfirstlane(C.tid >> 6); C.G = gridDim.x; C.bid = blockIdx.x;
    C.in = args.in; C.out = args.out; C.ws = args.ws;
    const int ph = args.ph_lo;
    if (KIND == 0) phase_p0(C);
    else if (KIND == 1) phase_p1(C);
    else if (KIND == 30) phase_final(C);
    else {
        const int i = (ph - 2) / 7, j = i >> 1; const bool conv = (i & 1) == 0;
        if (KIND == 2) prefix_phase(C, j);
        else if (KIND == 4) { if (i > 0) { prep_layer(C, i, 2, 0); __syncthreads(); } if (conv) dwconv_phase(C, j); else ugemm_phase(C, j); }
        else if (KIND == 5) readout_phase(C, j, i == DEPTH - 1);
        else if (KIND == 31) run_phase<0>(C, ph);
        else if (KIND == 32) run_phase<1>(C, ph);
        else if (KIND == 33) run_phase<2>(C, ph);
        else run_phase<3>(C, ph);
    }
}

#endif
#ifndef PROBE_RD
#define PROBE_RD 0
#endif
#if PROBE_RD
__global__ void __launch_bounds__(512, 2) probe_read_kernel(Args args) {
    extern __shared__ __attribute__((aligned(16))) unsigned char lds_raw[];
    Ctx C;
    C.lds = (LAS unsigned char*)lds_raw; C.tid = threadIdx.x; C.lane = C.tid & 63; C.wave = __builtin_amdgcn_readfirstlane(C.tid >> 6); C.G = gridDim.x; C.bid = blockIdx.x;
    C.in = args.in; C.out = args.out; C.ws = args.ws;
    readout_phase<PROBE_RD>(C, 1, true);
}
#endif
extern "C" void kernel_launch(void* const* d_in, const int* in_sizes, int n_in, void* d_out, int out_size, void* d_ws, size_t ws_size, hipStream_t stream) {
    static int grid = 0;
    if (grid == 0) {
        if (n_in != 22 || out_size != T * D || ws_size < WS_END + (PROBE_RD ? 20 * MiB : 0)) { fprintf(stderr, "kernel_launch: unexpected problem (n_in %d out %d ws %zu, need %zu)\n", n_in, out_size, ws_size, (size_t)WS_END); grid = -1; return; }
        int dev = 0, cus = 0;
        if (hipGetDevice(&dev) != hipSuccess || hipDeviceGetAttribute(&cus, hipDeviceAttributeMultiprocessorCount, dev) != hipSuccess) { grid = -1; return; }
        bool ok = true;
#if !ONE_LAUNCH
        ok &= hipFuncSetAttribute((const void*)phase_kernel<0>, hipFuncAttributeMaxDynamicSharedMemorySize, LDS_BYTES) == hipSuccess;
        ok &= hipFuncSetAttribute((const void*)phase_kernel<1>, hipFuncAttributeMaxDynamicSharedMemorySize, LDS_BYTES) == hipSuccess;
        ok &= hipFuncSetAttribute((const void*)phase_kernel<2>, hipFuncAttributeMaxDynamicSharedMemorySize, LDS_BYTES) == hipSuccess;
        ok &= hipFuncSetAttribute((const void*)phase_kernel<31>, hipFuncAttributeMaxDynamicSharedMemorySize, LDS_BYTES) == hipSuccess;
        ok &= hipFuncSetAttribute((const void*)phase_kernel<32>, hipFuncAttributeMaxDynamicSharedMemorySize, LDS_BYTES) == hipSuccess;
        ok &= hipFuncSetAttribute((const void*)phase_kernel<33>, hipFuncAttributeMaxDynamicSharedMemorySize, LDS_BYTES) == hipSuccess;
        ok &= hipFuncSetAttribute((const void*)phase_kernel<34>, hipFuncAttributeMaxDynamicSharedMemorySize, LDS_BYTES) == hipSuccess;
        ok &= hipFuncSetAttribute((const void*)phase_kernel<4>, hipFuncAttributeMaxDynamicSharedMemorySize, LDS_BYTES) == hipSuccess;
        ok &= hipFuncSetAttribute((const void*)phase_kernel<5>, hipFuncAttributeMaxDynamicSharedMemorySize, LDS_BYTES) == hipSuccess;
        ok &= hipFuncSetAttribute((const void*)phase_kernel<30>, hipFuncAttributeMaxDynamicSharedMemorySize, LDS_BYTES) == hipSuccess;
#endif
#if ONE_LAUNCH
        ok &= hipFuncSetAttribute((const void*)mega_kernel, hipFuncAttributeMaxDynamicSharedMemorySize, LDS_BYTES) == hipSuccess;
#endif
        if (!ok) { fprintf(stderr, "kernel_launch: hipFuncSetAttribute failed\n"); grid = -1; return; }
        grid = cus > 0 ? cus : 256;
    }
    if (grid < 0) return;
    Args a{};
    for (int i = 0; i < 22; ++i) a.in[i] = (const float*)d_in[i];
    a.out = (float*)d_out; a.ws = (unsigned char*)d_ws;
#if ONE_LAUNCH
    if (hipMemsetAsync((char*)d_ws + WS_CTL, 0, 65536, stream) != hipSuccess) { fprintf(stderr, "kernel_launch: memset failed\n"); return; }
    a.ph_lo = 0; a.ph_hi = NPHASE;
    hipLaunchKernelGGL(mega_kernel, dim3(grid), dim3(512), LDS_BYTES, stream, a);
    return;
#endif
#if !ONE_LAUNCH
    for (int ph = 0; ph < NPHASE; ++ph) {
        const int i = (ph - 2) / 7, sub = (ph - 2) % 7;
        if (ph >= 2 && ph < 30) { if ((sub == 2 || sub == 3) && (i & 1) == 0) continue; }
        a.ph_lo = ph; a.ph_hi = ph + 1;
        const dim3 g(grid), b(512);
        if (ph == 0) hipLaunchKernelGGL(phase_kernel<0>, g, b, LDS_BYTES, stream, a);
        else if (ph == 1) hipLaunchKernelGGL(phase_kernel<1>, g, b, LDS_BYTES, stream, a);
        else if (ph == 30) hipLaunchKernelGGL(phase_kernel<30>, g, b, LDS_BYTES, stream, a);
        else if (sub == 2) hipLaunchKernelGGL(phase_kernel<2>, g, b, LDS_BYTES, stream, a);
        else if (sub == 1) hipLaunchKernelGGL(phase_kernel<4>, g, b, LDS_BYTES, stream, a);
        else if (sub == 3) hipLaunchKernelGGL(phase_kernel<5>, g, b, LDS_BYTES, stream, a);
        else { const bool cv_ = (i & 1) == 0; if (sub == 0) { if (cv_) hipLaunchKernelGGL(phase_kernel<31>, g, b, LDS_BYTES, stream, a); else hipLaunchKernelGGL(phase_kernel<32>, g, b, LDS_BYTES, stream, a); }
               else if (sub == 5) hipLaunchKernelGGL(phase_kernel<33>, g, b, LDS_BYTES, stream, a); else hipLaunchKernelGGL(phase_kernel<34>, g, b, LDS_BYTES, stream, a); }
#ifdef PROBE_G
        if (ph == 30) { Args a2 = a; a2.ph_lo = PROBE_G; a2.ph_hi = PROBE_G + 1; const int i2 = (PROBE_G - 2) / 7, s2 = (PROBE_G - 2) % 7;
            if (s2 == 0 && (i2 & 1) == 0) hipLaunchKernelGGL(phase_kernel<31>, g, b, LDS_BYTES, stream, a2); else if (s2 == 0) hipLaunchKernelGGL(phase_kernel<32>, g, b, LDS_BYTES, stream, a2); else hipLaunchKernelGGL(phase_kernel<33>, g, b, LDS_BYTES, stream, a2); }
#endif
#if PROBE_RD
        if (ph == 30) { hipFuncSetAttribute((const void*)probe_read_kernel, hipFuncAttributeMaxDynamicSharedMemorySize, LDS_BYTES); hipLaunchKernelGGL(probe_read_kernel, g, b, LDS_BYTES, stream, a); }
#endif
        {   const bool conv = (i & 1) == 0;
            const bool dup = ((ph >= 2 && ph < 30) && (((PROBE_DUP & 32) && sub == 0 && conv) || ((PROBE_DUP & 64) && sub == 0 && !conv) || ((PROBE_DUP & 128) && sub == 5) || ((PROBE_DUP & 1) && (sub == 0 || sub == 5)) || ((PROBE_DUP & 2) && sub == 1 && !conv) || ((PROBE_DUP & 4) && sub == 1 && conv))) || ((PROBE_DUP & 16) && ph < 2);
            if (dup) {
                if (ph == 0) hipLaunchKernelGGL(phase_kernel<0>, g, b, LDS_BYTES, stream, a);
                else if (ph == 1) hipLaunchKernelGGL(phase_kernel<1>, g, b, LDS_BYTES, stream, a);
                else if (sub == 2) hipLaunchKernelGGL(phase_kernel<2>, g, b, LDS_BYTES, stream, a);
                else if (sub == 1) hipLaunchKernelGGL(phase_kernel<4>, g, b, LDS_BYTES, stream, a);
                else if (sub == 0 && conv) hipLaunchKernelGGL(phase_kernel<31>, g, b, LDS_BYTES, stream, a);
                else if (sub == 0) hipLaunchKernelGGL(phase_kernel<32>, g, b, LDS_BYTES, stream, a);
                else hipLaunchKernelGGL(phase_kernel<33>, g, b, LDS_BYTES, stream, a);
            } }
    }
#endif
}
```

Before: 3.468 ms.

## Fold norm gains into weights, store residual stream in bf16, retune phases

Prep now folds the RMSNorm gain and adaLN scale into the transposed bf16 weights, and reads weights with nontemporal loads. The residual stream is kept in bf16 in the output buffer with an interleaved column layout, and a row permutation is added to the A loads. Epilogue constants are preloaded, the grid barrier is simplified, and the context GEMM is scheduled before or after the main GEMM depending on block. Several residual-phase variants are added. This is many changes at once and risks precision loss from the bf16 residual and correctness issues in the barrier.

```diff
diff --git a/kernel.hip b/kernel.hip
--- a/kernel.hip
+++ b/kernel.hip
@@ -81,9 +81,10 @@
 
 __device__ __forceinline__ void relane(Ctx& C) {
     int wv = C.wave; asm volatile("" : "+s"(wv)); int ln = (int)__builtin_amdgcn_mbcnt_hi(~0u, __builtin_amdgcn_mbcnt_lo(~0u, 0u)); asm volatile("" : "+v"(ln));
-    C.wave = wv; C.lane = ln; C.tid = wv * 64 + ln;
-}
-template <int VSILU>
+    int bd = C.bid, gg = C.G; asm volatile("" : "+s"(bd), "+s"(gg));
+    C.wave = wv; C.lane = ln; C.tid = wv * 64 + ln; C.bid = bd; C.G = gg;
+}
+template <int VSILU, bool NTL = true  >
 __device__ __forceinline__ void gemv2_unit(Ctx& C, const float* W, int N, int n0, const float* v0, const float* v1, const float* bias, float* o0, float* o1, int pmode, int H) {
     LAS float* red = (LAS float*)C.lds;
     const int c4 = C.tid & 15, ks = C.tid >> 4;
@@ -91,7 +92,7 @@
 #pragma unroll 8
     for (int i = 0; i < 32; ++i) {
         const int k = ks * 32 + i;
-        const f32x4 w = *(const f32x4*)(W + (size_t)k * N + n0 + 4 * c4);
+        const f32x4 w = NTL ? __builtin_nontemporal_load((const f32x4*)(W + (size_t)k * N + n0 + 4 * c4)) : *(const f32x4*)(W + (size_t)k * N + n0 + 4 * c4);
         float x0 = v0[k], x1 = v1[k];
         if (VSILU) { x0 = siluf(x0); x1 = siluf(x1); }
         a0 += w * x0; a1 += w * x1;
@@ -109,17 +110,17 @@
     __syncthreads();
 }
 
-struct PrepItem { const float* W; bf16_t* WT; int K, N, pmode, H, k0, n0; };
+struct PrepItem { const float* W; bf16_t* WT; const float* sg; const float* sm; int K, N, pmode, H, k0, n0; };
 __device__ __forceinline__ bool prep_decode(Ctx& C, int i, int part, int it, PrepItem& P) {
     const int j = i >> 1; const bool conv = (i & 1) == 0;
     const int I_A = (part & 1) ? (conv ? 16 * 64 : 16 * 256) : 0, I_A2 = (part & 4) ? (conv ? 16 * 32 : 32 * 32) : 0, I_F1 = (part & 2) ? 16 * 176 : 0, I_F2 = (part & 2) ? 44 * 32 : 0;
     if (it >= I_A + I_A2 + I_F1 + I_F2) return false;
-    int r = it;
+    int r = it; P.sg = nullptr; P.sm = nullptr;
     if (r < I_A) { if (conv) { P.W = C.in[8] + (size_t)j * 1024 * 2048; P.K = 1024; P.N = 2048; P.pmode = 1; P.H = 1024; } else { P.W = C.in[16] + (size_t)j * 1024 * 8192; P.K = 1024; P.N = 8192; P.pmode = 2; P.H = 0; }
-                   P.WT = (bf16_t*)(C.ws + WS_WA); }
+                   P.WT = (bf16_t*)(C.ws + WS_WA); P.sg = C.in[6] + i * 1024; P.sm = (const float*)(C.ws + WS_MODV) + (i * 2) * 6144 + 1024; }
     else if ((r -= I_A) < I_A2) { if (conv) { P.W = C.in[14] + (size_t)j * 1024 * 1024; P.K = 1024; } else { P.W = C.in[18] + (size_t)j * 2048 * 1024; P.K = 2048; }
                    P.N = 1024; P.pmode = 0; P.H = 0; P.WT = (bf16_t*)(C.ws + WS_WA2); }
-    else if ((r -= I_A2) < I_F1) { P.W = C.in[19] + (size_t)i * 1024 * FF2; P.K = 1024; P.N = FF2; P.pmode = 1; P.H = DFF; P.WT = (bf16_t*)(C.ws + WS_WF1); }
+    else if ((r -= I_A2) < I_F1) { P.W = C.in[19] + (size_t)i * 1024 * FF2; P.K = 1024; P.N = FF2; P.pmode = 1; P.H = DFF; P.WT = (bf16_t*)(C.ws + WS_WF1); P.sg = C.in[7] + i * 1024; P.sm = (const float*)(C.ws + WS_MODV) + (i * 2) * 6144 + 4096; }
     else { r -= I_F1; P.W = C.in[20] + (size_t)i * DFF * 1024; P.K = DFF; P.N = 1024; P.pmode = 0; P.H = 0; P.WT = (bf16_t*)(C.ws + WS_WF2); }
     const int nblk = P.N / 32; P.k0 = 64 * (r / nblk); P.n0 = 32 * (r % nblk);
     return true;
@@ -128,30 +129,31 @@
     if (C.bid < cu_lo) return;
     LAS float* scr = (LAS float*)(C.lds + C.wave * 16384);
     const int gw = (C.bid - cu_lo) * 8 + C.wave, NGW = (C.G - cu_lo) * 8, lane = C.lane;
-    PrepItem P, Pn; f32x4 v[8], vn[8];
+    PrepItem P, Pn; f32x4 v[8], vn[8]; float sk[8], skn[8];
     bool have = prep_decode(C, i, part, gw, P);
     if (have) {
 #pragma unroll
-        for (int q = 0; q < 8; ++q) v[q] = *(const f32x4*)(P.W + (size_t)(P.k0 + 8 * q + (lane >> 3)) * P.N + P.n0 + 4 * (lane & 7));
+        for (int q = 0; q < 8; ++q) { const int k = P.k0 + 8 * q + (lane >> 3); v[q] = __builtin_nontemporal_load((const f32x4*)(P.W + (size_t)k * P.N + P.n0 + 4 * (lane & 7))); sk[q] = P.sg ? P.sg[k] * (1.f + P.sm[k]) : 1.f; }
     }
     for (int it = gw; have; it += NGW) {
         const bool havn = prep_decode(C, i, part, it + NGW, Pn);
         if (havn) {
 #pragma unroll
-            for (int q = 0; q < 8; ++q) vn[q] = *(const f32x4*)(Pn.W + (size_t)(Pn.k0 + 8 * q + (lane >> 3)) * Pn.N + Pn.n0 + 4 * (lane & 7));
-        }
-#pragma unroll
-        for (int q = 0; q < 8; ++q) { LAS float* d = scr + (8 * q + (lane >> 3)) * 33 + 4 * (lane & 7); d[0] = v[q][0]; d[1] = v[q][1]; d[2] = v[q][2]; d[3] = v[q][3]; }
+            for (int q = 0; q < 8; ++q) { const int k = Pn.k0 + 8 * q + (lane >> 3); vn[q] = __builtin_nontemporal_load((const f32x4*)(Pn.W + (size_t)k * Pn.N + Pn.n0 + 4 * (lane & 7))); skn[q] = Pn.sg ? Pn.sg[k] * (1.f + Pn.sm[k]) : 1.f; }
+        }
+#pragma unroll
+        for (int q = 0; q < 8; ++q) { LAS float* d = scr + (8 * q + (lane >> 3)) * 33 + 4 * (lane & 7); d[0] = v[q][0] * sk[q]; d[1] = v[q][1] * sk[q]; d[2] = v[q][2] * sk[q]; d[3] = v[q][3] * sk[q]; }
         asm volatile("s_waitcnt lgkmcnt(0)" ::: "memory");
         const int c = lane & 7;
-#pragma unroll
-        for (int jj = 0; jj < 4; ++jj) { const int n = (lane >> 3) + 8 * jj; const LAS float* sp = scr + (8 * c) * 33 + n;
-            u32x4 o; o.x = pk2(sp[0 * 33], sp[1 * 33]); o.y = pk2(sp[2 * 33], sp[3 * 33]); o.z = pk2(sp[4 * 33], sp[5 * 33]); o.w = pk2(sp[6 * 33], sp[7 * 33]);
+        const int rA = P.pmode ? 32 * (c >> 2) + 4 * (c & 3) : 8 * c, rB = P.pmode ? rA + 16 : rA + 4;
+#pragma unroll
+        for (int jj = 0; jj < 4; ++jj) { const int n = (lane >> 3) + 8 * jj; const LAS float* sp = scr + rA * 33 + n; const LAS float* sq = scr + rB * 33 + n;
+            u32x4 o; o.x = pk2(sp[0 * 33], sp[1 * 33]); o.y = pk2(sp[2 * 33], sp[3 * 33]); o.z = pk2(sq[0 * 33], sq[1 * 33]); o.w = pk2(sq[2 * 33], sq[3 * 33]);
             *(u32x4*)(P.WT + (size_t)perm_any(P.pmode, P.n0 + n, P.H) * P.K + P.k0 + 8 * c) = o; }
         asm volatile("s_waitcnt lgkmcnt(0)" ::: "memory");
         P = Pn; have = havn;
 #pragma unroll
-        for (int q = 0; q < 8; ++q) v[q] = vn[q];
+        for (int q = 0; q < 8; ++q) { v[q] = vn[q]; sk[q] = skn[q]; }
     }
 }
 
@@ -159,10 +161,10 @@
     const f32x4 p = *(const f32x4*)(stats + (size_t)row * 16 + 4 * fq);
     float s = (p[0] + p[1]) + (p[2] + p[3]);
     s += __shfl_xor(s, 16); s += __shfl_xor(s, 32);
-    return 1.0f / sqrtf(s * (1.0f / 1024.0f) + NORM_EPS);
+    return __builtin_amdgcn_rsqf(s * (1.0f / 1024.0f) + NORM_EPS);
 }
 struct EpiGLU {
-    static constexpr bool STATS = false, NEEDRS = true, PAIR2 = true;
+    static constexpr bool STATS = false, NEEDRS = true, PAIR2 = true, CVPRE = false;
     unsigned char* ws; int cvoff  , cvstride  , outoff  , ldo, act;
     float* stats;
     __device__ __forceinline__ float row_begin(int row, int fq) const { return row_rs((const float*)(ws + WS_STATS), row, fq); }
@@ -177,9 +179,13 @@
         *(u32x2*)((bf16_t*)(ws + outoff) + (size_t)row * ldo + oc) = w;
         return 0.f;
     }
-    __device__ __forceinline__ void item2(int row, int colp, f32x4 a0, f32x4 g0, f32x4 a1, f32x4 g1, float rs) const {
+    struct CV { f32x4 ca0, cg0, ca1, cg1; };
+    __device__ __forceinline__ CV load_cv(int row, int colp) const {
         const float* cv = (const float*)ws + cvoff + (row < T ? 0 : cvstride);
-        const f32x4 ca0 = *(const f32x4*)(cv + colp), cg0 = *(const f32x4*)(cv + colp + 16), ca1 = *(const f32x4*)(cv + colp + 128), cg1 = *(const f32x4*)(cv + colp + 144);
+        return CV{*(const f32x4*)(cv + colp), *(const f32x4*)(cv + colp + 16), *(const f32x4*)(cv + colp + 128), *(const f32x4*)(cv + colp + 144)};
+    }
+    __device__ __forceinline__ void item2(int row, int colp, f32x4 a0, f32x4 g0, f32x4 a1, f32x4 g1, float rs, const CV& cvv) const {
+        const f32x4 ca0 = cvv.ca0, cg0 = cvv.cg0, ca1 = cvv.ca1, cg1 = cvv.cg1;
         float o[8];
 #pragma unroll
         for (int e = 0; e < 4; ++e) { const float a = rs * a0[e] + ca0[e], g = rs * g0[e] + cg0[e]; o[e] = act == 0 ? a * sigmf(g) : siluf(a) * g;
@@ -190,8 +196,8 @@
     }
 };
 struct EpiRes {
-    static constexpr bool STATS = true, NEEDRS = false, PAIR2 = false;
-    unsigned char* ws; float* xl; const float* xin  ; const float* cin  ; const float* bias;
+    static constexpr bool STATS = true, NEEDRS = false, PAIR2 = false, CVPRE = false;
+    unsigned char* ws; bf16_t* xb  ; float* xl; const float* xin  ; const float* cin  ; const float* bias;
     int mgoff  , snoff  ;
     float* stats;
     __device__ __forceinline__ float row_begin(int, int) const { return 1.f; }
@@ -200,8 +206,8 @@
         float* xr = lat ? xl + (size_t)row * 1024 : (float*)(ws + WS_XCTX) + (size_t)(row - T) * 1024;
         const float* xi = lat ? xin + (size_t)row * 1024 : cin + (size_t)(row - T) * 1024;
         const float* mg = (const float*)ws + mgoff + (lat ? 0 : 6144); const float* sn = (const float*)ws + snoff + (lat ? 0 : 1024);
-        bf16_t* xs = (bf16_t*)(ws + WS_XS);
-        float ss = 0.f;
+        bf16_t* xs = xb;
+        float ss = 0.f; u32x4 w;
 #pragma unroll
         for (int hlf = 0; hlf < 2; ++hlf) {
             const int c = colp + 16 * hlf; const f32x4 v = hlf ? v1 : v0;
@@ -210,20 +216,27 @@
             const f32x4 xn = xo + m4 * (v + b4);
             *(f32x4*)(xr + c) = xn;
             ss += (xn[0] * xn[0] + xn[1] * xn[1]) + (xn[2] * xn[2] + xn[3] * xn[3]);
-            if (snoff >= 0) { const f32x4 s4 = *(const f32x4*)(sn + c); u32x2 w; w.x = pk2(xn[0] * s4[0], xn[1] * s4[1]); w.y = pk2(xn[2] * s4[2], xn[3] * s4[3]);
-                *(u32x2*)(xs + (size_t)row * 1024 + c) = w; }
-        }
+            if (snoff >= 0) { const f32x4 s4 = *(const f32x4*)(sn + c); const unsigned p0 = pk2(xn[0] * s4[0], xn[1] * s4[1]), p1 = pk2(xn[2] * s4[2], xn[3] * s4[3]); if (hlf) { w.z = p0; w.w = p1; } else { w.x = p0; w.y = p1; } }
+        }
+        if (snoff >= 0) *(u32x4*)(xs + (size_t)row * 1024 + (colp & ~31) + 2 * (colp & 31)) = w;
         return ss;
     }
 };
 struct EpiWin {
-    static constexpr bool STATS = false, NEEDRS = true, PAIR2 = false;
+    static constexpr bool STATS = false, NEEDRS = true, PAIR2 = false, CVPRE = true;
     unsigned char* ws; int cvoff;
     float* stats;
     __device__ __forceinline__ float row_begin(int row, int fq) const { return row_rs((const float*)(ws + WS_STATS), row, fq); }
     __device__ __forceinline__ float item(int row, int colp, f32x4 v0, f32x4 v1, float rs) const {
         const float* cv = (const float*)ws + cvoff + (row < T ? 0 : 8192);
-        const f32x4 c0 = *(const f32x4*)(cv + colp), c1 = *(const f32x4*)(cv + colp + 16);
+        return item_cv(row, colp, v0, v1, rs, *(const f32x4*)(cv + colp), *(const f32x4*)(cv + colp + 16));
+    }
+    struct CVW { f32x4 c[2][2]; };
+    __device__ __forceinline__ CVW load_cvw(int row, int colp) const {
+        const float* cv = (const float*)ws + cvoff + (row < T ? 0 : 8192);
+        return CVW{{{*(const f32x4*)(cv + colp), *(const f32x4*)(cv + colp + 16)}, {*(const f32x4*)(cv + colp + 128), *(const f32x4*)(cv + colp + 144)}}};
+    }
+    __device__ __forceinline__ float item_cv(int row, int colp, f32x4 v0, f32x4 v1, float rs, f32x4 c0, f32x4 c1) const {
         f32x4 a = v0 * rs + c0, b = v1 * rs + c1;
         if (colp < 2048) {
             if (row < T) {
@@ -277,7 +290,7 @@
     __device__ __forceinline__ void done(const Unit&) const {}
 };
 
-template <class Epi, class Sched, bool ALIGN_EPI = false, bool SP2 = false, bool SWAPMMA = false>
+template <class Epi, class Sched, bool ALIGN_EPI = false, bool SP2 = false, bool SWAPMMA = false, bool ROWPERM = false  >
 __device__ __forceinline__ void gemm_phase(PG8_LAS unsigned char* lds, const Gemm g, const Sched& S, const Epi& E) {
     int tid = threadIdx.x; asm volatile("" : "+v"(tid));
     const int wid = __builtin_amdgcn_readfirstlane(tid >> 6), lane = tid & 63, wr = wid >> 2, wc = wid & 3, fr = lane & 15, fq = lane >> 4;
@@ -285,7 +298,8 @@
     unsigned voffA[2], voffB[2];
 #pragma unroll
     for (int i = 0; i < 2; ++i) { int R, C; stage_rc(tid * 16 + i * 8192, R, C); const int Rb = Epi::PERM ? ((R & ~31) + perm32(R & 31)) : R;
-        voffA[i] = (unsigned)(R * K + C) * 2u; voffB[i] = (unsigned)(Rb * K + C) * 2u; }
+        const int Ra = ROWPERM ? ((R & ~31) + 8 * ((R >> 2) & 3) + 4 * ((R >> 4) & 1) + (R & 3)) : R;
+        voffA[i] = (unsigned)(Ra * K + C) * 2u; voffB[i] = (unsigned)(Rb * K + C) * 2u; }
     const size_t kstep = (size_t)(BK * 2);
     const size_t hstep = (size_t)HALF * K * 2;
     const size_t tstep = 2 * hstep;
@@ -402,15 +416,25 @@
     static constexpr bool PERM = false, AFTER_DRAIN = false;
     E0 e; int col_base;
     __device__ __forceinline__ void operator()(const pg8::f32x4 (&acc)[2][2][4][2], const pg8::Unit& u, int wr, int wc, int fr, int fq) const {
+        auto cvv = [&]() { if constexpr (E0::PAIR2) return e.load_cv(u.pm * 256, col_base + u.pn * 256 + wc * 32 + 4 * fq); else return 0; }();
+        auto cvw = [&]() { if constexpr (E0::CVPRE) return e.load_cvw(u.pm * 256, col_base + u.pn * 256 + wc * 32 + 4 * fq); else return 0; }();
+        float rs8[2][4];
+#pragma unroll
+        for (int ai = 0; ai < 2; ++ai)
+#pragma unroll
+            for (int m = 0; m < 4; ++m) rs8[ai][m] = e.row_begin(u.pm * 256 + ai * 128 + wr * 64 + m * 16 + fr, fq);
 #pragma unroll
         for (int ai = 0; ai < 2; ++ai)
 #pragma unroll
             for (int m = 0; m < 4; ++m) {
                 const int row = u.pm * 256 + ai * 128 + wr * 64 + m * 16 + fr;
-                const float rs = e.row_begin(row, fq);
+                const float rs = rs8[ai][m];
                 float ss = 0.f;
-                if constexpr (E0::PAIR2) e.item2(row, col_base + u.pn * 256 + wc * 32 + 4 * fq, acc[ai][0][m][0], acc[ai][0][m][1], acc[ai][1][m][0], acc[ai][1][m][1], rs);
-                else {
+                if constexpr (E0::PAIR2) e.item2(row, col_base + u.pn * 256 + wc * 32 + 4 * fq, acc[ai][0][m][0], acc[ai][0][m][1], acc[ai][1][m][0], acc[ai][1][m][1], rs, cvv);
+                else if constexpr (E0::CVPRE) {
+#pragma unroll
+                    for (int bj = 0; bj < 2; ++bj) ss += e.item_cv(row, col_base + u.pn * 256 + bj * 128 + wc * 32 + 4 * fq, acc[ai][bj][m][0], acc[ai][bj][m][1], rs, cvw.c[bj][0], cvw.c[bj][1]);
+                } else {
 #pragma unroll
                     for (int bj = 0; bj < 2; ++bj) ss += e.item(row, col_base + u.pn * 256 + bj * 128 + wc * 32 + 4 * fq, acc[ai][bj][m][0], acc[ai][bj][m][1], rs);
                 }
@@ -420,40 +444,51 @@
 };
 struct EpiResBig {
     static constexpr bool PERM = false, AFTER_DRAIN = false;
-    EpiRes e;
+    EpiRes e; LAS unsigned char* lds; bool first  , f32out  ;
+    template <bool FIRST>
+    __device__ __forceinline__ void half(const pg8::f32x4 (&acc)[2][2][4][2], const pg8::Unit& u, int ai, int wr, int wc, int fr, int fq, const LAS float* cvec) const {
+        bf16_t* xb = e.xb;
+        const int colb = u.pn * 256 + wc * 32 + 4 * fq, colg = u.pn * 256 + wc * 32 + 8 * fq;
+        const int rowb = u.pm * 256 + ai * 128 + wr * 64 + fr;
+        f32x4 xo[FIRST ? 4 : 1][2][2]; u32x4 raw[FIRST ? 1 : 4][2];
+#pragma unroll
+        for (int m = 0; m < 4; ++m)
+#pragma unroll
+            for (int bj = 0; bj < 2; ++bj) {
+                if constexpr (FIRST) {
+#pragma unroll
+                    for (int hl = 0; hl < 2; ++hl) xo[m][bj][hl] = *(const f32x4*)(e.xin + (size_t)(rowb + 16 * m) * 1024 + colb + 128 * bj + 16 * hl);
+                } else raw[m][bj] = *(const u32x4*)(xb + (size_t)(rowb + 16 * m) * 1024 + colg + 128 * bj);
+            }
+#pragma unroll
+        for (int m = 0; m < 4; ++m) {
+            const int row = rowb + 16 * m; float ss = 0.f;
+#pragma unroll
+            for (int bj = 0; bj < 2; ++bj) {
+                f32x4 xn[2];
+                if constexpr (FIRST) { xn[0] = xo[m][bj][0]; xn[1] = xo[m][bj][1]; }
+                else { const u32x4 r = raw[m][bj]; xn[0] = (f32x4){bflo(r.x), bfhi(r.x), bflo(r.y), bfhi(r.y)}; xn[1] = (f32x4){bflo(r.z), bfhi(r.z), bflo(r.w), bfhi(r.w)}; }
+#pragma unroll
+                for (int hl = 0; hl < 2; ++hl) {
+                    const int lc = 32 * bj + 16 * hl + 4 * fq;
+                    const f32x4 m4 = *(const LAS f32x4*)(cvec + lc), b4 = *(const LAS f32x4*)(cvec + 64 + lc);
+                    xn[hl] = xn[hl] + m4 * (acc[ai][bj][m][hl] + b4);
+                    ss += (xn[hl][0] * xn[hl][0] + xn[hl][1] * xn[hl][1]) + (xn[hl][2] * xn[hl][2] + xn[hl][3] * xn[hl][3]);
+                }
+                if (f32out) { *(f32x4*)(e.xl + (size_t)row * 1024 + colb + 128 * bj) = xn[0]; *(f32x4*)(e.xl + (size_t)row * 1024 + colb + 128 * bj + 16) = xn[1]; }
+                else { u32x4 xw; xw.x = pk2(xn[0][0], xn[0][1]); xw.y = pk2(xn[0][2], xn[0][3]); xw.z = pk2(xn[1][0], xn[1][1]); xw.w = pk2(xn[1][2], xn[1][3]); *(u32x4*)(xb + (size_t)row * 1024 + colg + 128 * bj) = xw; }
+            }
+            ss += __shfl_xor(ss, 16); ss += __shfl_xor(ss, 32); if (fq == 0) e.stats[(size_t)row * 16 + u.pn * 4 + wc] = ss;
+        }
+    }
     __device__ __forceinline__ void operator()(const pg8::f32x4 (&acc)[2][2][4][2], const pg8::Unit& u, int wr, int wc, int fr, int fq) const {
-        const float* mg = (const float*)e.ws + e.mgoff; const float* sn = (const float*)e.ws + e.snoff;
-        bf16_t* xs = (bf16_t*)(e.ws + WS_XS);
-        const int colb = u.pn * 256 + wc * 32 + 4 * fq;
-#pragma unroll
-        for (int ai = 0; ai < 2; ++ai) {
-            const int rowb = u.pm * 256 + ai * 128 + wr * 64 + fr;
-            f32x4 xo[4][2][2];
-#pragma unroll
-            for (int m = 0; m < 4; ++m)
-#pragma unroll
-                for (int bj = 0; bj < 2; ++bj)
-#pragma unroll
-                    for (int hl = 0; hl < 2; ++hl) xo[m][bj][hl] = *(const f32x4*)(e.xin + (size_t)(rowb + 16 * m) * 1024 + colb + 128 * bj + 16 * hl);
-#pragma unroll
-            for (int m = 0; m < 4; ++m) {
-                const int row = rowb + 16 * m; float ss = 0.f;
-#pragma unroll
-                for (int bj = 0; bj < 2; ++bj)
-#pragma unroll
-                    for (int hl = 0; hl < 2; ++hl) {
-                        const int c = colb + 128 * bj + 16 * hl;
-                        const f32x4 m4 = *(const f32x4*)(mg + c);
-                        f32x4 b4 = {0.f, 0.f, 0.f, 0.f}; if (e.bias) b4 = *(const f32x4*)(e.bias + c);
-                        const f32x4 xn = xo[m][bj][hl] + m4 * (acc[ai][bj][m][hl] + b4);
-                        *(f32x4*)(e.xl + (size_t)row * 1024 + c) = xn;
-                        ss += (xn[0] * xn[0] + xn[1] * xn[1]) + (xn[2] * xn[2] + xn[3] * xn[3]);
-                        if (e.snoff >= 0) { const f32x4 s4 = *(const f32x4*)(sn + c); u32x2 w; w.x = pk2(xn[0] * s4[0], xn[1] * s4[1]); w.y = pk2(xn[2] * s4[2], xn[3] * s4[3]);
-                            *(u32x2*)(xs + (size_t)row * 1024 + c) = w; }
-                    }
-                ss += __shfl_xor(ss, 16); ss += __shfl_xor(ss, 32); if (fq == 0) e.stats[(size_t)row * 16 + u.pn * 4 + wc] = ss;
-            }
-        }
+        LAS float* cvec = (LAS float*)(lds + 131072 + 2048 + (wr * 4 + wc) * 512);
+        {   const int l = fq * 16 + fr, col = u.pn * 256 + 128 * (l >> 5) + wc * 32 + (l & 31);
+            const float mgv = ((const float*)e.ws + e.mgoff)[col];
+            float bv = 0.f; if (e.bias) bv = e.bias[col];
+            cvec[l] = mgv; cvec[64 + l] = bv; }
+        if (first) { half<true>(acc, u, 0, wr, wc, fr, fq, cvec); half<true>(acc, u, 1, wr, wc, fr, fq, cvec); }
+        else { half<false>(acc, u, 0, wr, wc, fr, fq, cvec); half<false>(acc, u, 1, wr, wc, fr, fq, cvec); }
     }
 };
 struct EpiVt {
@@ -461,76 +496,98 @@
     unsigned char* ws; int cvoff;
     __device__ __forceinline__ void operator()(const pg8::f32x4 (&acc)[2][2][4][2], const pg8::Unit& u, int wr, int wc, int fr, int fq) const {
         bf16_t* vt = (bf16_t*)(ws + WS_VT);
+        const float* cv = (const float*)ws + cvoff + (u.pm * 256 < T ? 0 : 8192);
+        float c4[2][2];
+#pragma unroll
+        for (int bj = 0; bj < 2; ++bj)
+#pragma unroll
+            for (int n = 0; n < 2; ++n) c4[bj][n] = cv[2048 + u.pn * 256 + bj * 128 + wc * 32 + 16 * n + fr];
 #pragma unroll
         for (int ai = 0; ai < 2; ++ai)
 #pragma unroll
-            for (int m = 0; m < 4; ++m) {
-                const int rowb = u.pm * 256 + ai * 128 + wr * 64 + m * 16;
-                const float rsl = row_rs((const float*)(ws + WS_STATS), rowb + fr, fq);
-                float rsv[4];
-#pragma unroll
-                for (int e = 0; e < 4; ++e) rsv[e] = __shfl(rsl, 4 * fq + e);
-                const float* cv = (const float*)ws + cvoff + (rowb < T ? 0 : 8192);
+            for (int p = 0; p < 2; ++p) {
+                const int rowb = u.pm * 256 + ai * 128 + wr * 64 + 32 * p;
+                const float rsA = row_rs((const float*)(ws + WS_STATS), rowb + fr, fq), rsB = row_rs((const float*)(ws + WS_STATS), rowb + 16 + fr, fq);
+                float rs8[8];
+#pragma unroll
+                for (int e = 0; e < 8; ++e) { const float ra = __shfl(rsA, (8 * fq + e) & 15), rb = __shfl(rsB, (8 * fq + e) & 15); rs8[e] = fq < 2 ? ra : rb; }
 #pragma unroll
                 for (int bj = 0; bj < 2; ++bj)
 #pragma unroll
                     for (int n = 0; n < 2; ++n) {
-                        const int col = 2048 + u.pn * 256 + bj * 128 + wc * 32 + 16 * n + fr;
-                        const float c0 = cv[col]; const pg8::f32x4 a = acc[ai][bj][m][n];
-                        u32x2 w; w.x = pk2(a[0] * rsv[0] + c0, a[1] * rsv[1] + c0); w.y = pk2(a[2] * rsv[2] + c0, a[3] * rsv[3] + c0);
-                        *(u32x2*)(vt + (size_t)(col - 2048) * R + rowb + 4 * fq) = w;
+                        const int col = u.pn * 256 + bj * 128 + wc * 32 + 16 * n + fr; const float c0 = c4[bj][n];
+                        const pg8::f32x4 a0 = acc[ai][bj][2 * p][n], a1 = acc[ai][bj][2 * p + 1][n];
+                        u32x4 w; w.x = pk2(a0[0] * rs8[0] + c0, a0[1] * rs8[1] + c0); w.y = pk2(a0[2] * rs8[2] + c0, a0[3] * rs8[3] + c0);
+                        w.z = pk2(a1[0] * rs8[4] + c0, a1[1] * rs8[5] + c0); w.w = pk2(a1[2] * rs8[6] + c0, a1[3] * rs8[7] + c0);
+                        *(u32x4*)(vt + (size_t)col * R + rowb + 8 * fq) = w;
                     }
             }
     }
 };
-template <class Epi>
-__device__ __forceinline__ void sgemm_small(Ctx& C, const bf16_t* A, const bf16_t* Bt, int row_lo, int Mrows, int N, int K, const Epi& E, int n_lo, int n_hi) {
+template <int NT, int KS, class Epi>
+__device__ __forceinline__ void sgemm_small(Ctx& C, const bf16_t* A, const bf16_t* Bt, int row_lo, int Mrows, const Epi& E, int n_lo, int n_hi) {
+    constexpr int K = 256 * KS, K8 = 32 * KS;
+    constexpr int PD = NT == 16 ? 2 : (NT == 8 ? (KS < 4 ? KS : 4) : (KS < 6 ? KS : 6));
     const int w = C.wave, fr = C.lane & 15, fq = C.lane >> 4;
-    const int nM = Mrows / 16, nN = n_hi - n_lo, nU = nM * nN, K8 = K >> 3;
+    const int nM = Mrows / 16, nS = (n_hi - n_lo) * (16 / NT), nU = nM * nS;
     LAS f32x4* xch = (LAS f32x4*)C.lds;
     LAS float* sx = (LAS float*)(C.lds + 131072 + 1024);
-    for (int u = (C.G - 1 - C.bid); u < nU; u += C.G) {
-        const int un = n_lo + u / nM, um = u % nM;
-        const int row0 = row_lo + 16 * um, col0 = 256 * un;
-        f32x4 acc[16];
-#pragma unroll
-        for (int t = 0; t < 16; ++t) acc[t] = (f32x4){0.f, 0.f, 0.f, 0.f};
+    const bool xmap = C.G == 256 && (nU & 7) == 0;
+    const int per = xmap ? nU >> 3 : nU, ubase = xmap ? (C.bid & 7) * per : 0, ustep = xmap ? 32 : C.G;
+    for (int v = xmap ? C.bid >> 3 : C.bid; v < per; v += ustep) {
+        const int u = ubase + v, slab = u / nM, um = u % nM;
+        const int row0 = row_lo + 16 * um, col0 = 256 * n_lo + 16 * NT * slab;
+        f32x4 acc[NT];
+#pragma unroll
+        for (int t = 0; t < NT; ++t) acc[t] = (f32x4){0.f, 0.f, 0.f, 0.f};
         const bf16_t* ap = A + (size_t)(row0 + fr) * K + w * K8 + 8 * fq;
         const bf16_t* bp = Bt + (size_t)(col0 + fr) * K + w * K8 + 8 * fq;
-#pragma unroll 1
-        for (int k0 = 0; k0 < K8; k0 += 32) {
-            const bf16x8 af = *(const bf16x8*)(ap + k0);
-            bf16x8 bf[16];
-#pragma unroll
-            for (int t = 0; t < 16; ++t) bf[t] = *(const bf16x8*)(bp + (size_t)(16 * t) * K + k0);
-#pragma unroll
-            for (int t = 0; t < 16; ++t) acc[t] = __builtin_amdgcn_mfma_f32_16x16x32_bf16(bf[t], af, acc[t], 0, 0, 0);
-        }
-#pragma unroll
-        for (int t = 0; t < 16; ++t) xch[(w * 16 + t) * 64 + C.lane] = acc[t];
+        bf16x8 af[PD], bf[PD][NT];
+#pragma unroll
+        for (int s = 0; s < PD; ++s) {
+            af[s] = *(const bf16x8*)(ap + 32 * s);
+#pragma unroll
+            for (int t = 0; t < NT; ++t) bf[s][t] = *(const bf16x8*)(bp + (size_t)(16 * t) * K + 32 * s);
+        }
+#pragma unroll
+        for (int s = 0; s < KS; ++s) {
+            const int sl = s % PD;
+#pragma unroll
+            for (int t = 0; t < NT; ++t) acc[t] = __builtin_amdgcn_mfma_f32_16x16x32_bf16(bf[sl][t], af[sl], acc[t], 0, 0, 0);
+            if (s + PD < KS) {
+                af[sl] = *(const bf16x8*)(ap + 32 * (s + PD));
+#pragma unroll
+                for (int t = 0; t < NT; ++t) bf[sl][t] = *(const bf16x8*)(bp + (size_t)(16 * t) * K + 32 * (s + PD));
+            }
+            __builtin_amdgcn_sched_barrier(0);
+        }
+#pragma unroll
+        for (int t = 0; t < NT; ++t) xch[(w * NT + t) * 64 + C.lane] = acc[t];
         __syncthreads();
-        const int wc = w >> 1, bj = w & 1, t0 = 8 * bj + 2 * wc;
-        f32x4 v0 = {0.f, 0.f, 0.f, 0.f}, v1 = v0;
-#pragma unroll
-        for (int q = 0; q < 8; ++q) { v0 += xch[(q * 16 + t0) * 64 + C.lane]; v1 += xch[(q * 16 + t0 + 1) * 64 + C.lane]; }
         const int row = row0 + fr;
-        const float rs = E.row_begin(row, fq);
-        float ss = E.item(row, col0 + 128 * bj + 32 * wc + 4 * fq, v0, v1, rs);
+        float ss = 0.f;
+        if (w < NT / 2) {
+            f32x4 v0 = {0.f, 0.f, 0.f, 0.f}, v1 = v0;
+#pragma unroll
+            for (int q = 0; q < 8; ++q) { v0 += xch[(q * NT + 2 * w) * 64 + C.lane]; v1 += xch[(q * NT + 2 * w + 1) * 64 + C.lane]; }
+            const float rs = E.row_begin(row, fq);
+            ss = E.item(row, col0 + 32 * w + 4 * fq, v0, v1, rs);
+        }
         if constexpr (Epi::STATS) {
             ss += __shfl_xor(ss, 16); ss += __shfl_xor(ss, 32);
             if (fq == 0) sx[fr * 8 + w] = ss;
             __syncthreads();
-            if (fq == 0 && bj == 0) E.stats[(size_t)row * 16 + un * 4 + wc] = sx[fr * 8 + w] + sx[fr * 8 + w + 1];
+            if (fq == 0 && (w & 1) == 0 && w < NT / 2) E.stats[(size_t)row * 16 + (col0 >> 6) + (w >> 1)] = sx[fr * 8 + w] + sx[fr * 8 + w + 1];
         }
         __syncthreads();
     }
 }
-template <class E0>
+template <int NT, class E0>
 __device__ __forceinline__ void gemm_both(Ctx& C, const bf16_t* A, const bf16_t* Bt, int Mbig, int N, int K, const E0& E, int ctx_n_lo, int ctx_n_hi, int nb_lo = 0, int nb_hi = -1) {
     if (nb_hi < 0) nb_hi = N / 256;
     { pg8::Gemm g{A, Bt + (size_t)nb_lo * 256 * K, Mbig, (nb_hi - nb_lo) * 256, K}; pg8::StaticOrder S; S.init(Mbig, (nb_hi - nb_lo) * 256, C.G, C.bid); EpiAdapt<E0> EA{E, nb_lo * 256};
       pg8::gemm_phase<EpiAdapt<E0>, pg8::StaticOrder, true, true>(C.lds, g, S, EA); }
-    if (Mbig < R && ctx_n_hi > ctx_n_lo) { __syncthreads(); relane(C); sgemm_small(C, A, Bt, T, R - T, N, K, E, ctx_n_lo, ctx_n_hi); }
+    if (Mbig < R && ctx_n_hi > ctx_n_lo) { __syncthreads(); relane(C); sgemm_small<NT, 4>(C, A, Bt, T, R - T, E, ctx_n_lo, ctx_n_hi); }
 }
 __device__ __forceinline__ void dwconv_phase(Ctx& C, int j) {
     const bf16_t* U = (const bf16_t*)(C.ws + WS_U); bf16_t* A2 = (bf16_t*)(C.ws + WS_A2);
@@ -577,7 +634,7 @@
             float s = 0.f, q = 0.f;
 #pragma unroll
             for (int w = 0; w < 8; ++w) { s += part[(t * 8 + w) * 2]; q += part[(t * 8 + w) * 2 + 1]; }
-            const float mean = s * (1.f / 1024.f), var = q * (1.f / 1024.f) - mean * mean, rstd = 1.0f / sqrtf(var + LN_EPS);
+            const float mean = s * (1.f / 1024.f), var = q * (1.f / 1024.f) - mean * mean, rstd = __builtin_amdgcn_rsqf(var + LN_EPS);
             const float y0 = (o[t].x - mean) * rstd * g2.x + bb2.x, y1 = (o[t].y - mean) * rstd * g2.y + bb2.y;
             if (t < nv) *(unsigned*)(A2 + (size_t)(base + t0 + t) * 1024 + 2 * tid) = pk2(siluf(y0), siluf(y1));
         }
@@ -594,7 +651,7 @@
     for (int it0 = 0; it0 < 3; ++it0) {
         int set, sub;
         if (it0 < 2) { if (C.bid >= 256) break; const int x = C.bid & 7, ii = C.bid >> 3; set = it0 * 64 + x * 8 + (ii >> 2); sub = ii & 3; }
-        else { const int k = C.G - 1 - C.bid; if (k >= 16) break; set = 128 + (k >> 2); sub = k & 3; }
+        else { const int k = C.bid; if (k >= 16) break; set = 128 + (k >> 2); sub = k & 3; }
         const int slot = set >> 2, h = set & 3, dir = sub >> 1, dvh = sub & 1;
         const int ntok = slot < 32 ? 512 : 256, tokb = slot < 32 ? 512 * slot : T, nst = ntok / 32;
         const float gam = 1.0f - exp2f(C.in[17][(j * 2 + dir) * 4 + h]); const float L = log2f(gam);
@@ -623,12 +680,14 @@
 #pragma unroll
             for (int nt = 0; nt < 8; ++nt) acc[mt][nt] = (f32x4){0.f, 0.f, 0.f, 0.f};
         __syncthreads();
-        UG_DMA(0); UG_DMA(1); UG_DMA(2);
+        UG_DMA(0); UG_DMA(1);
 #pragma unroll 1
-        for (int st = 0; st < nst; ++st) {
-            asm volatile("s_waitcnt vmcnt(8)" ::: "memory");
+        for (int st2 = 0; st2 < nst; st2 += 2) {
+            asm volatile("s_waitcnt vmcnt(0)" ::: "memory");
             __builtin_amdgcn_s_barrier(); asm volatile("" ::: "memory");
-            UG_DMA(st + 3);
+            UG_DMA(st2 + 2); UG_DMA(st2 + 3);
+#pragma unroll 1
+          for (int st = st2; st < st2 + 2; ++st) {
             const float sf = exp2f(L * (float)(dir == 0 ? ntok - 32 - 32 * st : 32 * st));
             const unsigned sl = lds0 + (unsigned)((st & 3) * SLOT);
             u32x2 alo[4], ahi[4]; u32x4 bfv[4];
@@ -667,6 +726,7 @@
             for (int mt = 0; mt < 4; ++mt)
 #pragma unroll
                 for (int nt = 0; nt < 4; ++nt) acc[mt][nt + 4] = __builtin_amdgcn_mfma_f32_16x16x32_bf16(af[mt], __builtin_bit_cast(bf16x8, bfv[nt]), acc[mt][nt + 4], 0, 0, 0);
+          }
         }
         asm volatile("s_waitcnt vmcnt(0)" ::: "memory");
         bf16_t* sp = Scp + ((size_t)((slot * 4 + h) * 2 + dir) * 512) * 256;
@@ -714,8 +774,8 @@
     constexpr int QP = 264, PP = 136;
     constexpr int NROW = 16 * MT;
     LAS bf16_t* Qs = (LAS bf16_t*)C.lds;
-    LAS bf16_t* P = (LAS bf16_t*)(C.lds + NROW * QP * 2);
-    LAS float* red = (LAS float*)(C.lds + NROW * QP * 2 + NROW * PP * 2);
+    LAS bf16_t* P2 = (LAS bf16_t*)(C.lds + NROW * QP * 2);
+    LAS float* red = (LAS float*)(C.lds + NROW * QP * 2 + 2 * NROW * PP * 2);
     const int w = C.wave, tid = C.tid;
     const int nunits = MT == 8 ? 512 : 32;
     for (int u0 = (MT == 8 ? C.bid : C.G - 1 - C.bid); u0 < nunits; u0 += C.G) {
@@ -768,6 +828,7 @@
 #pragma unroll 1
             for (int kb = kb_lo; kb <= ((PV == 2 || PV == 5) ? kb_lo - 1 : kb_hi); ++kb) {
                 const int j0 = base + 128 * kb;
+                LAS bf16_t* P = P2 + (kb & 1) * (NROW * PP);
                 {
                     bf16x8 kf[8];
                     const bf16_t* k1 = Kb + (size_t)(j0 + 16 * w + fr) * 1024 + h * 256 + 8 * fq;
@@ -794,23 +855,24 @@
                         *(LAS u32x2*)(P + (16 * mt + fr) * PP + 16 * w + 4 * fq) = wv;
                     }
                 }
-                __syncthreads();
                 const bf16_t* vb = Vt + (size_t)(h * 512 + 64 * w + 16 * (fr >> 2) + (fr & 3)) * R + j0 + 8 * fq;
-#pragma unroll 1
-                for (int kh2 = 0; kh2 < 2; ++kh2) {
-                    bf16x8 vf[2][4];
-#pragma unroll
-                    for (int k2 = 0; k2 < 2; ++k2)
-#pragma unroll
-                        for (int nt = 0; nt < 4; ++nt) vf[k2][nt] = *(const bf16x8*)(vb + (size_t)(4 * nt) * R + 32 * (2 * kh2 + k2));
-#pragma unroll
-                    for (int k2 = 0; k2 < 2; ++k2)
-#pragma unroll
-                        for (int mt = 0; mt < MT; ++mt) { const bf16x8 pf = *(const LAS bf16x8*)(P + (16 * mt + fr) * PP + 32 * (2 * kh2 + k2) + 8 * fq);
-#pragma unroll
-                            for (int nt = 0; nt < 4; ++nt) acc[mt][nt] = __builtin_amdgcn_mfma_f32_16x16x32_bf16(vf[k2][nt], pf, acc[mt][nt], 0, 0, 0); }
+                {
+                    bf16x8 vf[4][4];
+#pragma unroll
+                    for (int k4 = 0; k4 < 4; ++k4)
+#pragma unroll
+                        for (int nt = 0; nt < 4; ++nt) vf[k4][nt] = *(const bf16x8*)(vb + (size_t)(4 * nt) * R + 32 * k4);
+                    asm volatile("s_waitcnt lgkmcnt(0)" ::: "memory");
+                    __builtin_amdgcn_s_barrier(); asm volatile("" ::: "memory");
+#pragma unroll
+                    for (int k4 = 0; k4 < 4; ++k4) {
+#pragma unroll
+                        for (int mt = 0; mt < MT; ++mt) { const bf16x8 pf = *(const LAS bf16x8*)(P + (16 * mt + fr) * PP + 32 * k4 + 8 * fq);
+#pragma unroll
+                            for (int nt = 0; nt < 4; ++nt) acc[mt][nt] = __builtin_amdgcn_mfma_f32_16x16x32_bf16(vf[k4][nt], pf, acc[mt][nt], 0, 0, 0); }
+                        __builtin_amdgcn_sched_barrier(0);
+                    }
                 }
-                __syncthreads();
             }
 #pragma unroll
             for (int mt = 0; mt < MT; ++mt) {
@@ -825,14 +887,15 @@
 #pragma unroll
             for (int mt = 0; mt < MT; ++mt)
 #pragma unroll
-                for (int np = 0; np < 2; ++np) gld[mt][np] = *(const u32x4*)((dir == 0 ? (const bf16_t*)GF : GB) + off0 + (size_t)(16 * mt) * 2048 + 8 * np);
-            __syncthreads();
+                for (int np = 0; np < 2; ++np) gld[mt][np] = __builtin_nontemporal_load((const u32x4*)((dir == 0 ? (const bf16_t*)GF : GB) + off0 + (size_t)(16 * mt) * 2048 + 8 * np));
+            asm volatile("s_waitcnt lgkmcnt(0)" ::: "memory");
+            __builtin_amdgcn_s_barrier(); asm volatile("" ::: "memory");
 #pragma unroll
             for (int mt = 0; mt < MT; ++mt) {
                 float tot = 0.f;
 #pragma unroll
                 for (int w2 = 0; w2 < 8; ++w2) tot += red[(16 * mt + fr) * 8 + w2];
-                const float rn = 1.0f / sqrtf(tot * (1.f / 512.f) + NORM_EPS);
+                const float rn = __builtin_amdgcn_rsqf(tot * (1.f / 512.f) + NORM_EPS);
 #pragma unroll
                 for (int np = 0; np < 2; ++np) {
                     const u32x4 g4 = gld[mt][np];
@@ -891,25 +954,28 @@
     float* s1 = (float*)(C.ws + WS_S1); float* s2 = (float*)(C.ws + WS_S2);
     for (int idx = C.bid * 512 + C.tid; idx < 8192; idx += C.G * 512) {
         const int i = idx >> 11, s = (idx >> 10) & 1, k = idx & 1023;
-        s1[idx] = C.in[6][i * 1024 + k] * (1.f + modv[(i * 2 + s) * 6144 + 1024 + k]);
-        s2[idx] = C.in[7][i * 1024 + k] * (1.f + modv[(i * 2 + s) * 6144 + 4096 + k]);
+        const float l1 = 1.f + modv[(i * 2) * 6144 + 1024 + k], l2 = 1.f + modv[(i * 2) * 6144 + 4096 + k];
+        s1[idx] = s ? (l1 != 0.f ? (1.f + modv[(i * 2 + 1) * 6144 + 1024 + k]) / l1 : 0.f) : C.in[6][i * 1024 + k] * l1;
+        s2[idx] = s ? (l2 != 0.f ? (1.f + modv[(i * 2 + 1) * 6144 + 4096 + k]) / l2 : 0.f) : C.in[7][i * 1024 + k] * l2;
     }
     float* cvA = (float*)(C.ws + WS_CVA); float* cvF = (float*)(C.ws + WS_CVF);
     for (int u = C.bid; u < 672; u += C.G) {
         if (u < 320) {
             int i, nbk; if (u < 32) { i = 0; nbk = u; } else if (u < 160) { i = 1; nbk = u - 32; } else if (u < 192) { i = 2; nbk = u - 160; } else { i = 3; nbk = u - 192; }
             const int j = i >> 1; const float* v0 = modv + (i * 2 + 0) * 6144; const float* v1 = modv + (i * 2 + 1) * 6144;
-            if ((i & 1) == 0) gemv2_unit<0>(C, C.in[8] + (size_t)j * 1024 * 2048, 2048, 64 * nbk, v0, v1, C.in[9] + j * 2048, cvA + (i * 2) * 8192, cvA + (i * 2 + 1) * 8192, 1, 1024);
+            if (i == 0) gemv2_unit<0, false>(C, C.in[8] + (size_t)j * 1024 * 2048, 2048, 64 * nbk, v0, v1, C.in[9] + j * 2048, cvA + (i * 2) * 8192, cvA + (i * 2 + 1) * 8192, 1, 1024);
+            else if ((i & 1) == 0) gemv2_unit<0>(C, C.in[8] + (size_t)j * 1024 * 2048, 2048, 64 * nbk, v0, v1, C.in[9] + j * 2048, cvA + (i * 2) * 8192, cvA + (i * 2 + 1) * 8192, 1, 1024);
             else gemv2_unit<0>(C, C.in[16] + (size_t)j * 1024 * 8192, 8192, 64 * nbk, v0, v1, nullptr, cvA + (i * 2) * 8192, cvA + (i * 2 + 1) * 8192, 2, 0);
         } else {
             const int i = (u - 320) / 88, nbk = (u - 320) % 88;
             const float* v0 = modv + (i * 2 + 0) * 6144 + 3072; const float* v1 = modv + (i * 2 + 1) * 6144 + 3072;
-            gemv2_unit<0>(C, C.in[19] + (size_t)i * 1024 * FF2, FF2, 64 * nbk, v0, v1, nullptr, cvF + (i * 2) * FF2, cvF + (i * 2 + 1) * FF2, 1, DFF);
-        }
-    }
-    bf16_t* xs = (bf16_t*)(C.ws + WS_XS); float* stats = (float*)(C.ws + WS_STATS); float* xctx = (float*)(C.ws + WS_XCTX);
+            if (i == 0) gemv2_unit<0, false>(C, C.in[19] + (size_t)i * 1024 * FF2, FF2, 64 * nbk, v0, v1, nullptr, cvF + (i * 2) * FF2, cvF + (i * 2 + 1) * FF2, 1, DFF);
+            else gemv2_unit<0>(C, C.in[19] + (size_t)i * 1024 * FF2, FF2, 64 * nbk, v0, v1, nullptr, cvF + (i * 2) * FF2, cvF + (i * 2 + 1) * FF2, 1, DFF);
+        }
+    }
+    bf16_t* xs = (bf16_t*)C.out; float* stats = (float*)(C.ws + WS_STATS); float* xctx = (float*)(C.ws + WS_XCTX);
     for (int row = C.bid * 8 + C.wave; row < R; row += C.G * 8) {
-        const bool lat = row < T; const int s = lat ? 0 : 1;
+        const bool lat = row < T;
         const float* src = lat ? C.in[0] + (size_t)row * 1024 : C.in[2] + (size_t)(row - T) * 1024;
         float ss = 0.f;
 #pragma unroll
@@ -917,9 +983,12 @@
             const int k = 4 * C.lane + 256 * jj;
             const f32x4 v = *(const f32x4*)(src + k);
             ss += (v[0] * v[0] + v[1] * v[1]) + (v[2] * v[2] + v[3] * v[3]);
-            const f32x4 g = *(const f32x4*)(C.in[6] + k), m = *(const f32x4*)(modv + s * 6144 + 1024 + k);
-            u32x2 w; w.x = pk2(v[0] * g[0] * (1.f + m[0]), v[1] * g[1] * (1.f + m[1])); w.y = pk2(v[2] * g[2] * (1.f + m[2]), v[3] * g[3] * (1.f + m[3]));
-            *(u32x2*)(xs + (size_t)row * 1024 + k) = w;
+            f32x4 f = {1.f, 1.f, 1.f, 1.f};
+            if (!lat) { const f32x4 ml = *(const f32x4*)(modv + 1024 + k), mc = *(const f32x4*)(modv + 6144 + 1024 + k);
+#pragma unroll
+                for (int e = 0; e < 4; ++e) { const float l1 = 1.f + ml[e]; f[e] = l1 != 0.f ? (1.f + mc[e]) / l1 : 0.f; } }
+            u32x2 w; w.x = pk2(v[0] * f[0], v[1] * f[1]); w.y = pk2(v[2] * f[2], v[3] * f[3]);
+            *(u32x2*)(xs + (size_t)row * 1024 + ((k & ~31) | ((k & 12) << 1) | ((k & 16) >> 2))) = w;
         }
 #pragma unroll
         for (int off = 1; off < 64; off <<= 1) ss += __shfl_xor(ss, off);
@@ -933,33 +1002,36 @@
         float s = C.lane < 16 ? stats[(size_t)row * 16 + C.lane] : 0.f;
 #pragma unroll
         for (int off = 1; off < 64; off <<= 1) s += __shfl_xor(s, off);
-        const float r = 1.0f / sqrtf(s * (1.f / 1024.f) + NORM_EPS);
-        float* xr = C.out + (size_t)row * 1024;
-#pragma unroll
-        for (int jj = 0; jj < 4; ++jj) { const int k = 4 * C.lane + 256 * jj; const f32x4 v = *(const f32x4*)(xr + k), g = *(const f32x4*)(C.in[21] + k); *(f32x4*)(xr + k) = v * r * g; }
+        const float r = __builtin_amdgcn_rsqf(s * (1.f / 1024.f) + NORM_EPS);
+        float* xr = C.out + (size_t)row * 1024; const float* xf = (const float*)(C.ws + WS_GF) + (size_t)row * 1024;
+#pragma unroll
+        for (int jj = 0; jj < 4; ++jj) { const int k = 4 * C.lane + 256 * jj; const f32x4 v = __builtin_nontemporal_load((const f32x4*)(xf + k)), g = *(const f32x4*)(C.in[21] + k); *(f32x4*)(xr + k) = v * r * g; }
     }
 }
 
 constexpr int NPHASE = 31;
-template <int SK  >
+template <int SK  , int RK = 0  >
 __device__ __forceinline__ void run_phase(Ctx& C, int ph) {
     const int i = (ph - 2) / 7, sub = (ph - 2) % 7, j = i >> 1; const bool conv = (i & 1) == 0;
     const bool last = i == DEPTH - 1;
     float* stats = (float*)(C.ws + WS_STATS);
-    const bf16_t* xs = (const bf16_t*)(C.ws + WS_XS);
+    const bf16_t* xs = (const bf16_t*)C.out;
     constexpr int F_MODV = (int)(WS_MODV / 4), F_S1 = (int)(WS_S1 / 4), F_S2 = (int)(WS_S2 / 4), F_CVA = (int)(WS_CVA / 4), F_CVF = (int)(WS_CVF / 4);
     if constexpr (SK == 0 || SK == 1) {
-        if constexpr (SK == 0) { EpiGLU E{C.ws, F_CVA + (i * 2) * 8192, 8192, (int)WS_U, 1024, 0, stats}; gemm_both(C, xs, (const bf16_t*)(C.ws + WS_WA), T, 2048, 1024, E, 0, 8); }
+        if constexpr (SK == 0) { EpiGLU E{C.ws, F_CVA + (i * 2) * 8192, 8192, (int)WS_U, 1024, 0, stats}; gemm_both<8>(C, xs, (const bf16_t*)(C.ws + WS_WA), T, 2048, 1024, E, 0, 8); }
         else {
             EpiWin E{C.ws, F_CVA + (i * 2) * 8192, stats};
             const bf16_t* WA = (const bf16_t*)(C.ws + WS_WA);
-            gemm_both(C, xs, WA, T, 8192, 1024, E, 0, 0, 0, 8);
+            const bool ctx_first = ((C.bid >> 3) & 1) != 0;
+            if (ctx_first) { sgemm_small<8, 4>(C, xs, WA, T, R - T, E, last ? 4 : 0, last ? 16 : 32); }
+            gemm_both<8>(C, xs, WA, T, 8192, 1024, E, 0, 0, 0, 8);
             { pg8::Gemm g{xs, WA + (size_t)2048 * 1024, T, 2048, 1024}; pg8::StaticOrder S; S.init(T, 2048, C.G, C.bid); EpiVt EV{C.ws, F_CVA + (i * 2) * 8192};
-              pg8::gemm_phase<EpiVt, pg8::StaticOrder, true, true, true>(C.lds, g, S, EV); }
-            gemm_both(C, xs, WA, T, 8192, 1024, E, last ? 4 : 0, last ? 16 : 32, 16, 32);
+              pg8::gemm_phase<EpiVt, pg8::StaticOrder, true, true, true, true>(C.lds, g, S, EV); }
+            gemm_both<8>(C, xs, WA, T, 8192, 1024, E, 0, 0, 16, 32);
+            if (!ctx_first) { __syncthreads(); relane(C); sgemm_small<8, 4>(C, xs, WA, T, R - T, E, last ? 4 : 0, last ? 16 : 32); }
         }
     } else if constexpr (SK == 2) {
-        EpiGLU E{C.ws, F_CVF + (i * 2) * FF2, FF2, (int)WS_H, DFF, 1, stats}; gemm_both(C, xs, (const bf16_t*)(C.ws + WS_WF1), last ? T : R, FF2, 1024, E, 0, 0);
+        EpiGLU E{C.ws, F_CVF + (i * 2) * FF2, FF2, (int)WS_H, DFF, 1, stats}; gemm_both<16>(C, xs, (const bf16_t*)(C.ws + WS_WF1), last ? T : R, FF2, 1024, E, 0, 0);
         if (!last) { __syncthreads(); relane(C); prep_layer(C, i + 1, 5, C.G == 256 ? 150 : 0); }
     } else {
         const bool f2 = sub == 6;
@@ -970,10 +1042,11 @@
         const bf16_t* Bt = (const bf16_t*)(C.ws + (f2 ? WS_WF2 : WS_WA2));
         const int K = f2 ? DFF : (conv ? 1024 : 2048);
         const bool first = (i == 0 && !f2);
-        EpiRes E{C.ws, C.out, first ? C.in[0] : (const float*)C.out, first ? C.in[2] : (const float*)(C.ws + WS_XCTX), bias, mgoff, snoff, stats};
-        { pg8::Gemm g{A, Bt, T, 1024, K}; pg8::StaticOrder S; S.init(T, 1024, C.G, C.bid); EpiResBig EB{E};
+        EpiRes E{C.ws, (bf16_t*)C.out, (float*)(C.ws + WS_GF), C.in[0], first ? C.in[2] : (const float*)(C.ws + WS_XCTX), bias, mgoff, snoff, stats};
+        { pg8::Gemm g{A, Bt, T, 1024, K}; pg8::StaticOrder S; S.init(T, 1024, C.G, C.bid); EpiResBig EB{E, C.lds, RK ? RK == 1 : first, RK ? RK == 3 : (f2 && last)};
           pg8::gemm_phase<EpiResBig, pg8::StaticOrder, true, true>(C.lds, g, S, EB); }
-        if (!last) { __syncthreads(); relane(C); sgemm_small(C, A, Bt, T, R - T, 1024, K, E, 0, 4); }
+        if (!last) { __syncthreads(); relane(C);
+            if (K == 1024) sgemm_small<4, 4>(C, A, Bt, T, R - T, E, 0, 4); else if (K == 2048) sgemm_small<4, 8>(C, A, Bt, T, R - T, E, 0, 4); else sgemm_small<4, 11>(C, A, Bt, T, R - T, E, 0, 4); }
     }
 }
 
@@ -1023,21 +1096,21 @@
             __builtin_amdgcn_fence(__ATOMIC_RELEASE, "agent");
             asm volatile("s_waitcnt vmcnt(0)" ::: "memory");
             const unsigned og = xb_add(&bar[XB_TOP], 1u);
+            __builtin_amdgcn_fence(__ATOMIC_ACQUIRE, "agent");
             const unsigned tg = og / nx;
             if (og + 1u == (tg + 1u) * nx) xb_add(&bar[XB_TOPGEN], 1u);
             else XB_SPIN(xb_ld(&bar[XB_TOPGEN]) == tg, bar);
-            __builtin_amdgcn_fence(__ATOMIC_ACQUIRE, "agent");
-            xb_add(&bar[XB_XGEN(b.x)], 1u);
             asm volatile("s_waitcnt vmcnt(0)" ::: "memory");
         } else {
-            XB_SPIN(xb_ld(&bar[XB_XGEN(b.x)]) == gen, bar);
             __builtin_amdgcn_fence(__ATOMIC_ACQUIRE, "agent");
             asm volatile("s_waitcnt vmcnt(0)" ::: "memory");
+            XB_SPIN(xb_ld(&bar[XB_TOPGEN]) == gen, bar);
+            asm volatile("" ::: "memory");
         }
     }
     __syncthreads();
 }
-constexpr int MISC_OFF = 131072 + 320;
+constexpr int MISC_OFF = LDS_BYTES - 512;
 constexpr int CW_BAR = 4096;
 
 #ifndef PROBE_DUP
@@ -1049,7 +1122,7 @@
     if (PH == 0) phase_p0(C);
     else if (PH == 1) phase_p1(C);
     else if (PH == 30) phase_final(C);
-    else if (sub == 1) { if (i > 0) { prep_layer(C, i, 2, 0); __syncthreads(); } if (conv) dwconv_phase(C, j); else ugemm_phase(C, j); }
+    else if (sub == 1) { if (i > 0) { prep_layer(C, i, 2, (!conv && C.G == 256) ? 16 : 0); __syncthreads(); } if (conv) dwconv_phase(C, j); else ugemm_phase(C, j); }
     else if (sub == 2) prefix_phase(C, j);
     else if (sub == 3) readout_phase(C, j, i == DEPTH - 1);
     else run_phase<(sub == 0 ? (conv ? 0 : 1) : (sub == 5 ? 2 : 3))>(C, PH);
@@ -1091,12 +1164,14 @@
     else {
         const int i = (ph - 2) / 7, j = i >> 1; const bool conv = (i & 1) == 0;
         if (KIND == 2) prefix_phase(C, j);
-        else if (KIND == 4) { if (i > 0) { prep_layer(C, i, 2, 0); __syncthreads(); } if (conv) dwconv_phase(C, j); else ugemm_phase(C, j); }
+        else if (KIND == 4) { if (i > 0) { prep_layer(C, i, 2, (!conv && C.G == 256) ? 16 : 0); __syncthreads(); } if (conv) dwconv_phase(C, j); else ugemm_phase(C, j); }
         else if (KIND == 5) readout_phase(C, j, i == DEPTH - 1);
         else if (KIND == 31) run_phase<0>(C, ph);
         else if (KIND == 32) run_phase<1>(C, ph);
         else if (KIND == 33) run_phase<2>(C, ph);
-        else run_phase<3>(C, ph);
+        else if (KIND == 34) run_phase<3, 1>(C, ph);
+        else if (KIND == 35) run_phase<3, 2>(C, ph);
+        else run_phase<3, 3>(C, ph);
     }
 }
 
@@ -1128,6 +1203,8 @@
         ok &= hipFuncSetAttribute((const void*)phase_kernel<32>, hipFuncAttributeMaxDynamicSharedMemorySize, LDS_BYTES) == hipSuccess;
         ok &= hipFuncSetAttribute((const void*)phase_kernel<33>, hipFuncAttributeMaxDynamicSharedMemorySize, LDS_BYTES) == hipSuccess;
         ok &= hipFuncSetAttribute((const void*)phase_kernel<34>, hipFuncAttributeMaxDynamicSharedMemorySize, LDS_BYTES) == hipSuccess;
+        ok &= hipFuncSetAttribute((const void*)phase_kernel<35>, hipFuncAttributeMaxDynamicSharedMemorySize, LDS_BYTES) == hipSuccess;
+        ok &= hipFuncSetAttribute((const void*)phase_kernel<36>, hipFuncAttributeMaxDynamicSharedMemorySize, LDS_BYTES) == hipSuccess;
         ok &= hipFuncSetAttribute((const void*)phase_kernel<4>, hipFuncAttributeMaxDynamicSharedMemorySize, LDS_BYTES) == hipSuccess;
         ok &= hipFuncSetAttribute((const void*)phase_kernel<5>, hipFuncAttributeMaxDynamicSharedMemorySize, LDS_BYTES) == hipSuccess;
         ok &= hipFuncSetAttribute((const void*)phase_kernel<30>, hipFuncAttributeMaxDynamicSharedMemorySize, LDS_BYTES) == hipSuccess;
@@ -1161,7 +1238,8 @@
         else if (sub == 1) hipLaunchKernelGGL(phase_kernel<4>, g, b, LDS_BYTES, stream, a);
         else if (sub == 3) hipLaunchKernelGGL(phase_kernel<5>, g, b, LDS_BYTES, stream, a);
         else { const bool cv_ = (i & 1) == 0; if (sub == 0) { if (cv_) hipLaunchKernelGGL(phase_kernel<31>, g, b, LDS_BYTES, stream, a); else hipLaunchKernelGGL(phase_kernel<32>, g, b, LDS_BYTES, stream, a); }
-               else if (sub == 5) hipLaunchKernelGGL(phase_kernel<33>, g, b, LDS_BYTES, stream, a); else hipLaunchKernelGGL(phase_kernel<34>, g, b, LDS_BYTES, stream, a); }
+               else if (sub == 5) hipLaunchKernelGGL(phase_kernel<33>, g, b, LDS_BYTES, stream, a);
+               else if (i == 0 && sub == 4) hipLaunchKernelGGL(phase_kernel<34>, g, b, LDS_BYTES, stream, a); else if (i == DEPTH - 1 && sub == 6) hipLaunchKernelGGL(phase_kernel<36>, g, b, LDS_BYTES, stream, a); else hipLaunchKernelGGL(phase_kernel<35>, g, b, LDS_BYTES, stream, a); }
 #ifdef PROBE_G
         if (ph == 30) { Args a2 = a; a2.ph_lo = PROBE_G; a2.ph_hi = PROBE_G + 1; const int i2 = (PROBE_G - 2) / 7, s2 = (PROBE_G - 2) % 7;
             if (s2 == 0 && (i2 & 1) == 0) hipLaunchKernelGGL(phase_kernel<31>, g, b, LDS_BYTES, stream, a2); else if (s2 == 0) hipLaunchKernelGGL(phase_kernel<32>, g, b, LDS_BYTES, stream, a2); else hipLaunchKernelGGL(phase_kernel<33>, g, b, LDS_BYTES, stream, a2); }
```

After: 2.888 ms. 1.2x faster.
